# Kernel tuning notes

Measured on AMD Instinct MI355X. Metric: run time of the kernel, lower is better.

## Reference

```python
"""Hybrid bidirectional encoder layer with Hymba-style parallel head groups.

Per layer:
  h = RMSNorm(x)
  z = h @ W_in (one combined projection, columns split between the two mixers)
  x = x + W_out [ DiffAttn(z_da) || BiRWKV7(z_rw) ]
  x = x + SquaredReLU-MLP(RMSNorm(x))
Both request groups run through the same layers with the same parameter arrays.
Inputs:  x_prompt (BATCH, SEQ, D_MODEL), x_sample (DEC_BATCH, DEC_SEQ, D_MODEL), weights.
Outputs: (y_prompt (BATCH, SEQ, D_MODEL), y_sample (DEC_BATCH, DEC_SEQ, D_MODEL)).
"""
import math
import jax
import jax.numpy as jnp
from jax import lax

D_MODEL = 1024
BATCH = 1
SEQ = 16384
DEPTH = 1
DEC_BATCH = 8
DEC_SEQ = 2048

DA_HEADS = 4
DA_HEAD_DIM = 64
DA_V_DIM = 2 * DA_HEAD_DIM
DA_WIDTH = DA_HEADS * DA_V_DIM
RW_WIDTH = D_MODEL - DA_WIDTH
RW_HEAD = 64
RW_HEADS = RW_WIDTH // RW_HEAD
DECAY_LORA = 64
ICLR_LORA = 64
GATE_LORA = 128
D_FF = 4 * D_MODEL
ROPE_THETA = 10000.0
Q_BLOCK = 128
NORM_EPS = 1e-6
LN_X_EPS = 64e-5
DA_QK_COLS = DA_HEADS * 2 * DA_HEAD_DIM
DA_COLS = 2 * DA_QK_COLS + DA_WIDTH
RW_COLS = 3 * RW_WIDTH + DECAY_LORA + ICLR_LORA + GATE_LORA
IN_COLS = DA_COLS + RW_COLS


def rms_norm(x, g, eps=NORM_EPS):
    xf = x.astype(jnp.float32)
    y = xf * lax.rsqrt(jnp.mean(xf * xf, axis=-1, keepdims=True) + eps)
    return (y * g.astype(jnp.float32)).astype(x.dtype)


def rope_tables(seq_len):
    inv_freq = 1.0 / (ROPE_THETA ** (jnp.arange(0, DA_HEAD_DIM, 2, dtype=jnp.float32) / DA_HEAD_DIM))
    ang = jnp.arange(seq_len, dtype=jnp.float32)[:, None] * inv_freq[None, :]
    ang = jnp.concatenate([ang, ang], axis=-1)
    return jnp.cos(ang), jnp.sin(ang)


def apply_rope(x, cos, sin):
    half = DA_HEAD_DIM // 2
    xf = x.astype(jnp.float32)
    rot = jnp.concatenate([-xf[..., half:], xf[..., :half]], axis=-1)
    c = cos[None, :, None, None, :]
    s = sin[None, :, None, None, :]
    return (xf * c + rot * s).astype(x.dtype)


def diff_attention(q, k, v, lam):
    B, S = q.shape[0], q.shape[1]
    nb = S // Q_BLOCK
    scale = DA_HEAD_DIM ** -0.5
    qb = jnp.moveaxis(q.reshape(B, nb, Q_BLOCK, DA_HEADS, 2, DA_HEAD_DIM), 1, 0)

    def one_block(q_blk):
        s = jnp.einsum("bqhcd,bkhcd->bhcqk", q_blk, k, preferred_element_type=jnp.float32) * scale
        p = jax.nn.softmax(s, axis=-1)
        attn = p[:, :, 0] - lam * p[:, :, 1]
        return jnp.einsum("bhqk,bkhe->bqhe", attn.astype(v.dtype), v)

    o = lax.map(one_block, qb)
    return jnp.moveaxis(o, 0, 1).reshape(B, S, DA_HEADS, DA_V_DIM)


def diff_attn_mixer(z, cos, sin, lambda_init, q_norm_g, k_norm_g, lam_q1, lam_k1, lam_q2, lam_k2, subln_g):
    B, S = z.shape[0], z.shape[1]
    q = z[..., :DA_QK_COLS].reshape(B, S, DA_HEADS, 2, DA_HEAD_DIM)
    k = z[..., DA_QK_COLS:2 * DA_QK_COLS].reshape(B, S, DA_HEADS, 2, DA_HEAD_DIM)
    v = z[..., 2 * DA_QK_COLS:].reshape(B, S, DA_HEADS, DA_V_DIM)
    q = apply_rope(rms_norm(q, q_norm_g), cos, sin)
    k = apply_rope(rms_norm(k, k_norm_g), cos, sin)
    lam = (jnp.exp(jnp.sum(lam_q1.astype(jnp.float32) * lam_k1.astype(jnp.float32)))
           - jnp.exp(jnp.sum(lam_q2.astype(jnp.float32) * lam_k2.astype(jnp.float32)))
           + lambda_init)
    o = diff_attention(q, k, v, lam)
    o = rms_norm(o, subln_g) * (1.0 - lambda_init)
    return o.reshape(B, S, DA_WIDTH)


def rwkv7_scan(r, w, k, v, a, b):
    def step(state, inp):
        r_t, w_t, k_t, v_t, a_t, b_t = inp
        sa = jnp.einsum("dbhij,dbhj->dbhi", state, a_t)
        state = (state * w_t[..., None, :] + sa[..., :, None] * b_t[..., None, :]
                 + v_t[..., :, None] * k_t[..., None, :])
        y = jnp.einsum("dbhij,dbhj->dbhi", state, r_t)
        return state, y

    s0 = jnp.zeros(r.shape[1:] + (RW_HEAD,), jnp.float32)
    _, y = lax.scan(step, s0, (r, w, k, v, a, b))
    return y


def rwkv7_mixer(z, mu_prev, mu_next, w0, w_up, a0, a_up, g_up, k_k, k_a, r_k, ln_x_g, ln_x_b):
    B, S = z.shape[0], z.shape[1]
    zf = z.astype(jnp.float32)
    z_prev = jnp.pad(zf[:, :-1], ((0, 0), (1, 0), (0, 0)))
    z_next = jnp.pad(zf[:, 1:], ((0, 0), (0, 1), (0, 0)))
    zf = zf + mu_prev * (z_prev - zf) + mu_next * (z_next - zf)
    o1, o2, o3 = RW_WIDTH, 2 * RW_WIDTH, 3 * RW_WIDTH
    o4 = o3 + DECAY_LORA
    o5 = o4 + ICLR_LORA
    r, k, v = zf[..., :o1], zf[..., o1:o2], zf[..., o2:o3]
    w_dn, a_dn, g_dn = zf[..., o3:o4], zf[..., o4:o5], zf[..., o5:]
    w_log = -jax.nn.softplus(-(w0[:, None, None, :] + jnp.einsum("bsr,drc->dbsc", jnp.tanh(w_dn), w_up))) - 0.5
    decay = jnp.exp(-jnp.exp(w_log))
    a_rate = jax.nn.sigmoid(a0[:, None, None, :] + jnp.einsum("bsr,drc->dbsc", a_dn, a_up))
    g = jnp.einsum("bsr,rc->bsc", jax.nn.sigmoid(g_dn), g_up)

    def heads(t):
        return t.reshape(t.shape[:-1] + (RW_HEADS, RW_HEAD))

    kk = heads(k * k_k)
    kk = kk * lax.rsqrt(jnp.sum(kk * kk, axis=-1, keepdims=True) + 1e-12)
    k_dir = heads(k[None] * (1.0 + (a_rate - 1.0) * k_a))
    a_dir = heads(a_rate)
    decay = heads(decay)
    r_h, v_h = heads(r), heads(v)

    def both(t):
        return jnp.broadcast_to(t[None], (2,) + t.shape)

    def time_major(t):
        t = jnp.stack([t[0], jnp.flip(t[1], axis=1)])
        return jnp.moveaxis(t, 2, 0)

    y = rwkv7_scan(time_major(both(r_h)), time_major(decay), time_major(k_dir),
                   time_major(both(v_h)), time_major(both(-kk)), time_major(kk[None] * a_dir))
    y = jnp.moveaxis(y, 0, 2)
    y = y[0] + jnp.flip(y[1], axis=1)
    mean = jnp.mean(y, axis=-1, keepdims=True)
    var = jnp.mean(jnp.square(y - mean), axis=-1, keepdims=True)
    y = ((y - mean) * lax.rsqrt(var + LN_X_EPS)).reshape(B, S, RW_WIDTH) * ln_x_g + ln_x_b
    bonus = jnp.sum(r_h[None] * k_dir * r_k, axis=-1, keepdims=True) * v_h[None]
    y = y + jnp.sum(bonus, axis=0).reshape(B, S, RW_WIDTH)
    return (y * g).astype(z.dtype)


def encoder_layer(x, cos, sin, lambda_init, norm1_g, w_in, q_norm_g, k_norm_g, lam_q1, lam_k1,
                  lam_q2, lam_k2, subln_g, mu_prev, mu_next, w0, w_up, a0, a_up, g_up, k_k, k_a,
                  r_k, ln_x_g, ln_x_b, w_out, norm2_g, w_ff1, w_ff2):
    h = rms_norm(x, norm1_g)
    z = jnp.einsum("bsd,dc->bsc", h, w_in)
    o_da = diff_attn_mixer(z[..., :DA_COLS], cos, sin, lambda_init, q_norm_g, k_norm_g,
                           lam_q1, lam_k1, lam_q2, lam_k2, subln_g)
    o_rw = rwkv7_mixer(z[..., DA_COLS:], mu_prev, mu_next, w0, w_up, a0, a_up, g_up,
                       k_k, k_a, r_k, ln_x_g, ln_x_b)
    mixed = jnp.concatenate([o_da, o_rw.astype(o_da.dtype)], axis=-1)
    x = x + jnp.einsum("bsc,cd->bsd", mixed, w_out)
    h2 = rms_norm(x, norm2_g)
    u = jax.nn.relu(jnp.einsum("bsd,df->bsf", h2, w_ff1))
    return x + jnp.einsum("bsf,fd->bsd", u * u, w_ff2)


def setup_inputs(seed: int = 0) -> dict:
    key = jax.random.key(seed)
    ks = jax.random.split(key, 32)
    f32 = jnp.float32
    nrm = lambda i, shape: jax.random.normal(ks[i], shape, f32)
    L = DEPTH
    return {
        "x_prompt": nrm(0, (BATCH, SEQ, D_MODEL)),
        "x_sample": nrm(1, (DEC_BATCH, DEC_SEQ, D_MODEL)),
        "norm1_g": 1.0 + 0.02 * nrm(2, (L, D_MODEL)),
        "w_in": nrm(3, (L, D_MODEL, IN_COLS)) * D_MODEL ** -0.5,
        "q_norm_g": 1.0 + 0.02 * nrm(4, (L, DA_HEAD_DIM)),
        "k_norm_g": 1.0 + 0.02 * nrm(5, (L, DA_HEAD_DIM)),
        "lam_q1": 0.1 * nrm(6, (L, DA_HEAD_DIM)),
        "lam_k1": 0.1 * nrm(7, (L, DA_HEAD_DIM)),
        "lam_q2": 0.1 * nrm(8, (L, DA_HEAD_DIM)),
        "lam_k2": 0.1 * nrm(9, (L, DA_HEAD_DIM)),
        "subln_g": 1.0 + 0.02 * nrm(10, (L, DA_V_DIM)),
        "mu_prev": jax.random.uniform(ks[11], (L, RW_COLS), f32, 0.0, 0.5),
        "mu_next": jax.random.uniform(ks[12], (L, RW_COLS), f32, 0.0, 0.5),
        "w0": jax.random.uniform(ks[13], (L, 2, RW_WIDTH), f32, -4.0, 0.0),
        "w_up": 0.5 * nrm(14, (L, 2, DECAY_LORA, RW_WIDTH)) * DECAY_LORA ** -0.5,
        "a0": 0.1 * nrm(15, (L, 2, RW_WIDTH)),
        "a_up": 0.5 * nrm(16, (L, 2, ICLR_LORA, RW_WIDTH)) * ICLR_LORA ** -0.5,
        "g_up": nrm(17, (L, GATE_LORA, RW_WIDTH)) * GATE_LORA ** -0.5,
        "k_k": 0.85 + 0.05 * nrm(18, (L, RW_WIDTH)),
        "k_a": 1.0 + 0.05 * nrm(19, (L, RW_WIDTH)),
        "r_k": 0.1 * nrm(20, (L, RW_HEADS, RW_HEAD)),
        "ln_x_g": 1.0 + 0.02 * nrm(21, (L, RW_WIDTH)),
        "ln_x_b": 0.02 * nrm(22, (L, RW_WIDTH)),
        "w_out": nrm(23, (L, D_MODEL, D_MODEL)) * D_MODEL ** -0.5,
        "norm2_g": 1.0 + 0.02 * nrm(24, (L, D_MODEL)),
        "w_ff1": nrm(25, (L, D_MODEL, D_FF)) * D_MODEL ** -0.5,
        "w_ff2": nrm(26, (L, D_FF, D_MODEL)) * D_FF ** -0.5,
    }


def reference(x_prompt, x_sample, norm1_g, w_in, q_norm_g, k_norm_g, lam_q1, lam_k1, lam_q2,
              lam_k2, subln_g, mu_prev, mu_next, w0, w_up, a0, a_up, g_up, k_k, k_a, r_k,
              ln_x_g, ln_x_b, w_out, norm2_g, w_ff1, w_ff2):
    def run(x):
        cos, sin = rope_tables(x.shape[1])
        for l in range(DEPTH):
            lambda_init = 0.8 - 0.6 * math.exp(-0.3 * l)
            x = encoder_layer(x, cos, sin, lambda_init, norm1_g[l], w_in[l], q_norm_g[l],
                              k_norm_g[l], lam_q1[l], lam_k1[l], lam_q2[l], lam_k2[l],
                              subln_g[l], mu_prev[l], mu_next[l], w0[l], w_up[l], a0[l],
                              a_up[l], g_up[l], k_k[l], k_a[l], r_k[l], ln_x_g[l], ln_x_b[l],
                              w_out[l], norm2_g[l], w_ff1[l], w_ff2[l])
        return x

    y_prompt = run(x_prompt)
    y_sample = run(x_sample)
    return (y_prompt, y_sample)
```

## Files before the change

kernel.hip:

```cpp
#include <hip/hip_runtime.h>
#include <hip/hip_cooperative_groups.h>
#include <cstdio>
#include <cstdint>
namespace cg = cooperative_groups;

#define LAS __attribute__((address_space(3)))
typedef unsigned short bf16_t;
typedef short bf16x8 __attribute__((ext_vector_type(8)));
typedef short s16x4 __attribute__((ext_vector_type(4)));
typedef float f32x4 __attribute__((ext_vector_type(4)));
typedef float f32x16 __attribute__((ext_vector_type(16)));
typedef unsigned u32x4 __attribute__((ext_vector_type(4)));
typedef unsigned u32x2 __attribute__((ext_vector_type(2)));
typedef float f32x2_t __attribute__((ext_vector_type(2)));
typedef __bf16 bf16x2_t __attribute__((ext_vector_type(2)));

constexpr int MTOK = 32768, DM = 1024, ZP = 3328, DFF = 4096;
constexpr int SP = 16384, SS = 2048;
constexpr int ZQ = 0, ZK = 512, ZV = 1024, ZRR = 1536, ZRK = 2048, ZRV = 2560, ZWD = 3072, ZAD = 3136, ZGD = 3200;
constexpr int ZXN2 = 2048;
constexpr float NORM_EPS = 1e-6f, LNX_EPS = 64e-5f;
constexpr float QSCALE = 0.125f * 1.4426950408889634f;
constexpr float LAMBDA_INIT = 0.2f;
constexpr int NCHUNK_P = SP / 64, NCHUNK_S = SS / 64;

constexpr size_t MiB = 1u << 20;
constexpr size_t WS_CTL = 0;
constexpr size_t WS_WIN = 1 * MiB, WS_WOUT = 8 * MiB, WS_W1 = 10 * MiB, WS_W2 = 18 * MiB;
constexpr size_t WS_ROPE = 26 * MiB;
constexpr size_t WS_LORA = 30 * MiB;
constexpr size_t WS_ROWSQ = 31 * MiB;
constexpr size_t WS_BONUS = 33 * MiB;
constexpr size_t WS_Z = 36 * MiB;
constexpr size_t WS_END = 244 * MiB;
static_assert(WS_Z + (size_t)MTOK * ZP * 2 <= WS_END, "ws map");
constexpr size_t SLOT_BYTES = 32768;

__device__ __forceinline__ unsigned cvt_pk_bf16(float lo, float hi) { f32x2_t v = {lo, hi}; bf16x2_t b = __builtin_convertvector(v, bf16x2_t); return __builtin_bit_cast(unsigned, b); }
__device__ __forceinline__ float bf2f(unsigned short u) { return __uint_as_float(((unsigned)u) << 16); }
__device__ __forceinline__ float bflo(unsigned u) { return __uint_as_float(u << 16); }
__device__ __forceinline__ float bfhi(unsigned u) { return __uint_as_float(u & 0xffff0000u); }
__device__ __forceinline__ unsigned short f2bf(float f) { return (unsigned short)(cvt_pk_bf16(f, 0.f) & 0xffffu); }
__device__ __forceinline__ float wave_sum(float v) {
#pragma unroll
    for (int o = 1; o < 64; o <<= 1) v += __shfl_xor(v, o);
    return v;
}
#define LDS_WAIT() asm volatile("s_waitcnt lgkmcnt(0)" ::: "memory")
#define VM_WAIT() asm volatile("s_waitcnt vmcnt(0)" ::: "memory")

namespace pg8 {
constexpr int BM = 256, BK = 64, HALF = 128, HTB = HALF * BK * 2, STAGE_BYTES = 8 * HTB, NXCD = 8, WGM = 8;
__host__ __device__ __forceinline__ int lds_byte(int r, int c) { const int st = (r >> 4) * 2 + (c >> 5), rr = r & 15, cc = c & 31, ob = rr * 64 + cc * 2; return st * 1024 + (ob ^ (((ob >> 9) & 1) << 5)); }
__host__ __device__ __forceinline__ void stage_rc(int b, int& R, int& C) { const int st = b / 1024, sb = b % 1024, swz = sb ^ (((sb >> 9) & 1) << 5); R = (st >> 1) * 16 + swz / 64; C = (st & 1) * 32 + (swz % 64) / 2; }
__host__ __device__ __forceinline__ int perm32(int rho) { const int n = rho >> 4, i = rho & 15; return 8 * (i >> 2) + 4 * n + (i & 3); }
struct Unit { int pm, pn; };
struct Gemm { const char* A; const bf16_t* Bt; int M, N, K; int lda; int jkt; int jbytes; };
struct StaticOrder {
    int nM, nN, nwg, G, c;
    __host__ __device__ void init(int M, int N, int G_, int c_) { nM = M / BM; nN = N / BM; nwg = nM * nN; G = G_; c = c_; }
    __host__ __device__ bool next(int i, Unit& u) const {
        const long L = (long)i * G + c; if (L >= nwg) return false;
        int wgid = (int)L; { const int q = nwg / NXCD, r = nwg % NXCD, xcd = wgid % NXCD, off = wgid / NXCD; wgid = (xcd < r ? xcd * (q + 1) : r * (q + 1) + (xcd - r) * q) + off; }
        const int nig = WGM * nN, gid = wgid / nig, fm = gid * WGM, gsz = (nM - fm) < WGM ? (nM - fm) : WGM;
        u.pm = fm + ((wgid % nig) % gsz); u.pn = (wgid % nig) / gsz; return true;
    }
};

struct EpiZ {
    static constexpr bool PERM = true;
    bf16_t* O; int ldc;
    __device__ __forceinline__ void operator()(const f32x4 (&acc)[2][2][4][2], const Unit& u, int wr, int wc, int fr, int fq) const {
        const int row0 = u.pm * BM + wr * 64 + fr, col0 = u.pn * BM + wc * 32 + 8 * fq;
#pragma unroll
        for (int ai = 0; ai < 2; ++ai)
#pragma unroll
            for (int m = 0; m < 4; ++m) { bf16_t* rowp = O + (size_t)(row0 + ai * HALF + m * 16) * ldc + col0;
#pragma unroll
                for (int bj = 0; bj < 2; ++bj) { const f32x4 v0 = acc[ai][bj][m][0], v1 = acc[ai][bj][m][1];
                    u32x4 w; w.x = cvt_pk_bf16(v0[0], v0[1]); w.y = cvt_pk_bf16(v0[2], v0[3]); w.z = cvt_pk_bf16(v1[0], v1[1]); w.w = cvt_pk_bf16(v1[2], v1[3]);
                    *(u32x4*)(rowp + bj * HALF) = w; } }
    }
};
struct EpiOut {
    static constexpr bool PERM = false;
    const float* xp; const float* xs; float* out; bf16_t* Z; float* rowsq;
    __device__ __forceinline__ void operator()(const f32x4 (&acc)[2][2][4][2], const Unit& u, int wr, int wc, int fr, int fq) const {
        const int col0 = u.pn * BM + wc * 32 + 4 * fq;
#pragma unroll
        for (int ai = 0; ai < 2; ++ai)
#pragma unroll
            for (int m = 0; m < 4; ++m) { const int r = u.pm * BM + ai * HALF + wr * 64 + m * 16 + fr;
                const float* xr = (r < SP ? xp + (size_t)r * DM : xs + (size_t)(r - SP) * DM) + col0; float* orow = out + (size_t)r * DM + col0; bf16_t* zr = Z + (size_t)r * ZP + ZXN2 + col0;
                float ss = 0.f;
#pragma unroll
                for (int bj = 0; bj < 2; ++bj)
#pragma unroll
                    for (int n = 0; n < 2; ++n) { const f32x4 xv = *(const f32x4*)(xr + bj * HALF + n * 16); const f32x4 o = xv + acc[ai][bj][m][n];
                        *(f32x4*)(orow + bj * HALF + n * 16) = o; ss += (o[0] * o[0] + o[1] * o[1]) + (o[2] * o[2] + o[3] * o[3]);
                        u32x2 w; w.x = cvt_pk_bf16(o[0], o[1]); w.y = cvt_pk_bf16(o[2], o[3]); *(u32x2*)(zr + bj * HALF + n * 16) = w; }
                ss += __shfl_xor(ss, 16); ss += __shfl_xor(ss, 32);
                if (fq == 0) rowsq[(size_t)r * 16 + u.pn * 4 + wc] = ss;
                if (m & 1) asm volatile("" ::: "memory"); }
    }
};
struct EpiUp {
    static constexpr bool PERM = true;
    char* H; const float* rowsq; int row_off;
    __device__ __forceinline__ void operator()(const f32x4 (&acc)[2][2][4][2], const Unit& u, int wr, int wc, int fr, int fq) const {
        const int row0 = u.pm * BM + wr * 64 + fr, col0 = u.pn * BM + wc * 32 + 8 * fq;
#pragma unroll
        for (int ai = 0; ai < 2; ++ai)
#pragma unroll
            for (int m = 0; m < 4; ++m) { const int r = row0 + ai * HALF + m * 16; const f32x4* rq = (const f32x4*)(rowsq + (size_t)(row_off + r) * 16);
                const f32x4 q0 = rq[0], q1 = rq[1], q2 = rq[2], q3 = rq[3];
                const float ssum = ((q0[0] + q0[1]) + (q0[2] + q0[3])) + ((q1[0] + q1[1]) + (q1[2] + q1[3])) + ((q2[0] + q2[1]) + (q2[2] + q2[3])) + ((q3[0] + q3[1]) + (q3[2] + q3[3]));
                const float rstd = __builtin_amdgcn_rsqf(ssum * (1.0f / DM) + NORM_EPS);
                char* rowp = H + (size_t)r * 13312;
#pragma unroll
                for (int bj = 0; bj < 2; ++bj) { const int c = col0 + bj * HALF; f32x4 v0 = acc[ai][bj][m][0] * rstd, v1 = acc[ai][bj][m][1] * rstd;
#pragma unroll
                    for (int e = 0; e < 4; ++e) { const float a = fmaxf(v0[e], 0.f), b = fmaxf(v1[e], 0.f); v0[e] = a * a; v1[e] = b * b; }
                    u32x4 w; w.x = cvt_pk_bf16(v0[0], v0[1]); w.y = cvt_pk_bf16(v0[2], v0[3]); w.z = cvt_pk_bf16(v1[0], v1[1]); w.w = cvt_pk_bf16(v1[2], v1[3]);
                    *(u32x4*)(rowp + (size_t)c * 2 + (c >= 2048 ? 2560 : 0)) = w; } }
    }
};
struct EpiDown {
    static constexpr bool PERM = false;
    float* out; int row_off;
    __device__ __forceinline__ void operator()(const f32x4 (&acc)[2][2][4][2], const Unit& u, int wr, int wc, int fr, int fq) const {
        const int col0 = u.pn * BM + wc * 32 + 4 * fq;
#pragma unroll
        for (int ai = 0; ai < 2; ++ai)
#pragma unroll
            for (int m = 0; m < 4; ++m) { const int r = row_off + u.pm * BM + ai * HALF + wr * 64 + m * 16 + fr; float* orow = out + (size_t)r * DM + col0;
#pragma unroll
                for (int bj = 0; bj < 2; ++bj)
#pragma unroll
                    for (int n = 0; n < 2; ++n) { const f32x4 xv = *(const f32x4*)(orow + bj * HALF + n * 16); *(f32x4*)(orow + bj * HALF + n * 16) = xv + acc[ai][bj][m][n]; }
                if (m & 1) asm volatile("" ::: "memory"); }
    }
};

template <class Epi, class Sched, bool ALIGN_EPI>
__device__ __forceinline__ void gemm_phase(LAS unsigned char* lds, const Gemm g, const Sched& S, const Epi& E) {
    int tid_ = threadIdx.x; asm volatile("" : "+v"(tid_));
    const int tid = tid_, wid = __builtin_amdgcn_readfirstlane(tid >> 6), lane = tid & 63, wr = wid >> 2, wc = wid & 3, fr = lane & 15, fq = lane >> 4;
    const int K = g.K, nt = K / BK;
    unsigned voffA[2], voffB[2];
#pragma unroll
    for (int i = 0; i < 2; ++i) { int R, C; stage_rc(tid * 16 + i * 8192, R, C); const int Rb = Epi::PERM ? ((R & ~31) + perm32(R & 31)) : R;
        voffA[i] = (unsigned)(R * g.lda + C * 2); voffB[i] = (unsigned)(Rb * K + C) * 2u; }
    const size_t kstep = (size_t)(BK * 2);
    const size_t hstepA = (size_t)HALF * g.lda, tstepA = 2 * hstepA;
    const size_t hstepB = (size_t)HALF * K * 2, tstepB = 2 * hstepB;
    const unsigned ldsw = (unsigned)wid * 1024u;
    const int aoff = lds_byte(wr * 64 + fr, fq * 8), boff = lds_byte(wc * 32 + fr, fq * 8);
#define PG8_AOFF(kt) ((size_t)(kt) * kstep + ((kt) >= g.jkt ? (size_t)g.jbytes : (size_t)0))
#define PG8_SA(b, h) (((b) * 2 + (h)) * HTB)
#define PG8_SB(b, h) ((4 + (b) * 2 + (h)) * HTB)
#define PG8_STAGE(bufoff, gbase, voff) do { _Pragma("unroll") for (int _i = 0; _i < 2; ++_i) \
        __builtin_amdgcn_global_load_lds((const unsigned*)((const char*)(gbase) + (voff)[_i]), (LAS unsigned*)(lds + (bufoff) + ldsw + _i * 8192), 16, 0, 0); } while (0)
#define PG8_LDA(dst, b, h) do { _Pragma("unroll") for (int m = 0; m < 4; ++m) _Pragma("unroll") for (int k = 0; k < 2; ++k) dst[m][k] = *(const LAS bf16x8*)(lds + PG8_SA(b, h) + aoff + m * 2048 + k * 1024); } while (0)
#define PG8_LDB(dst, b, h) do { _Pragma("unroll") for (int n = 0; n < 2; ++n) _Pragma("unroll") for (int k = 0; k < 2; ++k) dst[n][k] = *(const LAS bf16x8*)(lds + PG8_SB(b, h) + boff + n * 2048 + k * 1024); } while (0)
#define PG8_MMA(ai, bj, At, Bt) do { __builtin_amdgcn_s_setprio(1); _Pragma("unroll") for (int m = 0; m < 4; ++m) _Pragma("unroll") for (int n = 0; n < 2; ++n) _Pragma("unroll") for (int k = 0; k < 2; ++k) \
        acc[ai][bj][m][n] = __builtin_amdgcn_mfma_f32_16x16x32_bf16(Bt[n][k], At[m][k], acc[ai][bj][m][n], 0, 0, 0); __builtin_amdgcn_s_setprio(0); } while (0)
#define PG8_WAIT_V(n) asm volatile("s_waitcnt vmcnt(" #n ")" ::: "memory")
#define PG8_WAIT_L(n) asm volatile("s_waitcnt lgkmcnt(" #n ")" ::: "memory")
#define PG8_BAR __builtin_amdgcn_s_barrier()
#define PG8_SCHED __builtin_amdgcn_sched_barrier(0)
    Unit cur, nxt; int ui = 0;
    if (!S.next(0, cur)) return;
    f32x4 acc[2][2][4][2];
#pragma unroll
    for (int a = 0; a < 2; ++a)
#pragma unroll
        for (int b = 0; b < 2; ++b)
#pragma unroll
            for (int m = 0; m < 4; ++m)
#pragma unroll
                for (int n = 0; n < 2; ++n) acc[a][b][m][n] = (f32x4){0.f, 0.f, 0.f, 0.f};
    bf16x8 At[4][2], B0[2][2], B1[2][2];
    const char* cA = g.A + (size_t)cur.pm * tstepA; const char* cB = (const char*)g.Bt + (size_t)cur.pn * tstepB;
    {
        PG8_STAGE(PG8_SB(0, 0), cB, voffB); PG8_STAGE(PG8_SB(0, 1), cB + hstepB, voffB); PG8_STAGE(PG8_SA(0, 0), cA + PG8_AOFF(0), voffA); PG8_STAGE(PG8_SA(0, 1), cA + hstepA + PG8_AOFF(0), voffA);
        if (wr == 1) PG8_BAR;
        PG8_WAIT_V(2); PG8_BAR;
        PG8_STAGE(PG8_SB(1, 0), cB + kstep, voffB); PG8_STAGE(PG8_SA(1, 0), cA + PG8_AOFF(1), voffA); PG8_STAGE(PG8_SB(1, 1), cB + hstepB + kstep, voffB);
        PG8_WAIT_V(6); PG8_BAR;
    }
    for (;;) {
        const bool has_next = S.next(ui + 1, nxt);
        const char* nA = has_next ? g.A + (size_t)nxt.pm * tstepA : cA; const char* nB = has_next ? (const char*)g.Bt + (size_t)nxt.pn * tstepB : cB;
        for (int t = 0; t < nt; t += 2) {
            const bool last = (t == nt - 2);
            const char* a1 = cA + PG8_AOFF(t + 1);
            const char* a2 = last ? nA + PG8_AOFF(0) : cA + PG8_AOFF(t + 2); const char* b2 = last ? nB : cB + (size_t)(t + 2) * kstep;
            const char* a3 = last ? nA + PG8_AOFF(1) : cA + PG8_AOFF(t + 3); const char* b3 = b2 + kstep;
            PG8_LDB(B0, 0, 0); PG8_LDB(B1, 0, 1); PG8_SCHED; PG8_LDA(At, 0, 0); PG8_STAGE(PG8_SA(1, 1), a1 + hstepA, voffA);
            PG8_WAIT_V(8); PG8_WAIT_L(0); PG8_BAR; PG8_MMA(0, 0, At, B0); PG8_MMA(0, 1, At, B1); PG8_BAR; PG8_SCHED;
            PG8_LDA(At, 0, 1); PG8_STAGE(PG8_SB(0, 0), b2, voffB); PG8_STAGE(PG8_SB(0, 1), b2 + hstepB, voffB); PG8_STAGE(PG8_SA(0, 0), a2, voffA);
            PG8_WAIT_V(8); PG8_WAIT_L(0); PG8_BAR; PG8_MMA(1, 0, At, B0); PG8_MMA(1, 1, At, B1); PG8_BAR; PG8_SCHED;
            PG8_LDB(B0, 1, 0); PG8_LDB(B1, 1, 1); PG8_SCHED; PG8_LDA(At, 1, 0); PG8_STAGE(PG8_SA(0, 1), a2 + hstepA, voffA);
            PG8_WAIT_V(8); PG8_WAIT_L(0); PG8_BAR; PG8_MMA(0, 0, At, B0); PG8_MMA(0, 1, At, B1); PG8_BAR; PG8_SCHED;
            PG8_LDA(At, 1, 1); PG8_STAGE(PG8_SB(1, 0), b3, voffB); PG8_STAGE(PG8_SB(1, 1), b3 + hstepB, voffB); PG8_STAGE(PG8_SA(1, 0), a3, voffA);
            PG8_WAIT_V(8); PG8_WAIT_L(0); PG8_BAR; PG8_MMA(1, 0, At, B0); PG8_MMA(1, 1, At, B1); PG8_BAR; PG8_SCHED;
        }
        if constexpr (ALIGN_EPI) { if (wr == 0) PG8_BAR; }
        E(acc, cur, wr, wc, fr, fq);
        if (!has_next) break;
#pragma unroll
        for (int a = 0; a < 2; ++a)
#pragma unroll
            for (int b = 0; b < 2; ++b)
#pragma unroll
                for (int m = 0; m < 4; ++m)
#pragma unroll
                    for (int n = 0; n < 2; ++n) acc[a][b][m][n] = (f32x4){0.f, 0.f, 0.f, 0.f};
        cur = nxt; cA = nA; cB = nB; ++ui;
        if constexpr (ALIGN_EPI) { if (wr == 1) PG8_BAR; }
    }
    PG8_WAIT_V(0);
    if constexpr (!ALIGN_EPI) { if (wr == 0) PG8_BAR; }
    PG8_BAR;
#undef PG8_AOFF
#undef PG8_SA
#undef PG8_SB
#undef PG8_STAGE
#undef PG8_LDA
#undef PG8_LDB
#undef PG8_MMA
#undef PG8_WAIT_V
#undef PG8_WAIT_L
#undef PG8_BAR
#undef PG8_SCHED
}
}

constexpr int NWAVES = 8, NTHR = 512;
constexpr int LDS_BYTES = 163840;
struct Args {
    const float* in[27]; float* out; unsigned char* ws; int ph_lo, ph_hi;
};
struct Frame {
    LAS unsigned char* lds; int tid, lane, wave, vcu, G;
};
constexpr int PTRS_OFF = LDS_BYTES - 256;
__device__ __forceinline__ const float* inp(LAS unsigned char* lds, int i) { return *(const float* LAS*)(lds + PTRS_OFF + i * 8); }
__device__ __forceinline__ int seq_row0(int q) { return q == 0 ? 0 : SP + (q - 1) * SS; }
__device__ __forceinline__ int seq_len(int q) { return q == 0 ? SP : SS; }

__device__ __forceinline__ void p0_transpose_item(const float* W, int K, int N, bf16_t* WT, const float* kscale, LAS float* scr, int item, int lane) {
    const int nblk = N / 32, kb = item / nblk, nb = item % nblk, k0 = 64 * kb, n0 = 32 * nb;
#pragma unroll 8
    for (int i = 0; i < 32; ++i) { const int kk = 2 * i + (lane >> 5); float v = W[(size_t)(k0 + kk) * N + n0 + (lane & 31)]; if (kscale) v *= kscale[k0 + kk]; scr[kk * 33 + (lane & 31)] = v; }
    LDS_WAIT(); asm volatile("" ::: "memory");
    const int c = lane & 7;
#pragma unroll
    for (int j = 0; j < 4; ++j) { const int n = (lane >> 3) + 8 * j; const LAS float* s = scr + (8 * c) * 33 + n;
        u32x4 o; o.x = cvt_pk_bf16(s[0 * 33], s[1 * 33]); o.y = cvt_pk_bf16(s[2 * 33], s[3 * 33]); o.z = cvt_pk_bf16(s[4 * 33], s[5 * 33]); o.w = cvt_pk_bf16(s[6 * 33], s[7 * 33]);
        *(u32x4*)(WT + (size_t)(n0 + n) * K + k0 + 8 * c) = o; }
    LDS_WAIT(); asm volatile("" ::: "memory");
}
__device__ __forceinline__ void p0_prologue(const Frame& F, const Args& a) {
    LAS float* scr = (LAS float*)(F.lds + F.wave * 16384);
    const int gw = F.vcu * NWAVES + F.wave, NGW = F.G * NWAVES;
    unsigned char* ws = a.ws;
    constexpr int I_IN = (DM / 64) * (ZP / 32), I_O = (DM / 64) * (DM / 32), I_1 = (DM / 64) * (DFF / 32), I_2 = (DFF / 64) * (DM / 32);
    for (int it = gw; it < I_IN + I_O + I_1 + I_2; it += NGW) {
        int r = it;
        if (r < I_IN) { p0_transpose_item(a.in[3], DM, ZP, (bf16_t*)(ws + WS_WIN), nullptr, scr, r, F.lane); continue; } r -= I_IN;
        if (r < I_O) { p0_transpose_item(a.in[23], DM, DM, (bf16_t*)(ws + WS_WOUT), nullptr, scr, r, F.lane); continue; } r -= I_O;
        if (r < I_1) { p0_transpose_item(a.in[25], DM, DFF, (bf16_t*)(ws + WS_W1), a.in[24], scr, r, F.lane); continue; } r -= I_1;
        p0_transpose_item(a.in[26], DFF, DM, (bf16_t*)(ws + WS_W2), nullptr, scr, r, F.lane);
    }
    bf16_t* XN = (bf16_t*)a.out; const float* g1 = a.in[2];
    for (int m = gw; m < MTOK; m += NGW) {
        const float* xrow = m < SP ? a.in[0] + (size_t)m * DM : a.in[1] + (size_t)(m - SP) * DM;
        const f32x4* xr = (const f32x4*)xrow + F.lane; f32x4 v[4]; float s = 0.f;
#pragma unroll
        for (int j = 0; j < 4; ++j) { v[j] = xr[64 * j]; s += (v[j][0] * v[j][0] + v[j][1] * v[j][1]) + (v[j][2] * v[j][2] + v[j][3] * v[j][3]); }
        const float rstd = 1.0f / sqrtf(wave_sum(s) * (1.f / DM) + NORM_EPS);
        u32x2* o8 = (u32x2*)(XN + (size_t)m * DM) + F.lane;
#pragma unroll
        for (int j = 0; j < 4; ++j) { const f32x4 gv = ((const f32x4*)g1)[F.lane + 64 * j]; u32x2 w; w.x = cvt_pk_bf16(v[j][0] * rstd * gv[0], v[j][1] * rstd * gv[1]); w.y = cvt_pk_bf16(v[j][2] * rstd * gv[2], v[j][3] * rstd * gv[3]); o8[64 * j] = w; }
    }
    const int gt = F.vcu * NTHR + F.tid, NGT = F.G * NTHR;
    float* rope = (float*)(ws + WS_ROPE);
    for (int e = gt; e < SP * 32; e += NGT) { const int pos = e >> 5, i = e & 31;
        const float invf = 1.0f / powf(10000.0f, (float)(2 * i) / 64.0f); const float ang = (float)pos * invf; float sn, cs; sincosf(ang, &sn, &cs);
        rope[2 * e] = cs; rope[2 * e + 1] = sn; }
    bf16_t* wupT = (bf16_t*)(ws + WS_LORA); bf16_t* aupT = wupT + 2 * 512 * 64; bf16_t* gupT = aupT + 2 * 512 * 64;
    for (int e = gt; e < 2 * 512 * 64; e += NGT) { const int d = e >> 15, c = (e >> 6) & 511, r = e & 63;
        wupT[e] = f2bf(a.in[14][((size_t)d * 64 + r) * 512 + c]); aupT[e] = f2bf(a.in[16][((size_t)d * 64 + r) * 512 + c]); }
    for (int e = gt; e < 512 * 128; e += NGT) { const int c = e >> 7, r = e & 127; gupT[e] = f2bf(a.in[17][(size_t)r * 512 + c]); }
}

__device__ __forceinline__ void qk_prep(const Frame& F, const Args& a) {
    const int gw = F.vcu * NWAVES + F.wave, NGW = F.G * NWAVES;
    bf16_t* Z = (bf16_t*)(a.ws + WS_Z); const float* rope = (const float*)(a.ws + WS_ROPE);
    const int g = F.lane >> 2, qd = F.lane & 3;
    const float* gain = (g < 8) ? a.in[4] : a.in[5];
    float glo[8], ghi[8];
#pragma unroll
    for (int j = 0; j < 8; ++j) { glo[j] = gain[8 * qd + j]; ghi[j] = gain[32 + 8 * qd + j]; }
    const float osc = (g < 8) ? QSCALE : 1.0f;
    for (int m = gw; m < MTOK; m += NGW) {
        const int pos = m < SP ? m : ((m - SP) & (SS - 1));
        bf16_t* p = Z + (size_t)m * ZP + g * 64 + 8 * qd;
        const u32x4 lo4 = *(const u32x4*)p, hi4 = *(const u32x4*)(p + 32);
        float lo[8], hi[8];
#pragma unroll
        for (int j = 0; j < 4; ++j) { lo[2 * j] = bflo(lo4[j]); lo[2 * j + 1] = bfhi(lo4[j]); hi[2 * j] = bflo(hi4[j]); hi[2 * j + 1] = bfhi(hi4[j]); }
        float ss = 0.f;
#pragma unroll
        for (int j = 0; j < 8; ++j) ss += lo[j] * lo[j] + hi[j] * hi[j];
        ss += __shfl_xor(ss, 1); ss += __shfl_xor(ss, 2);
        const float rstd = 1.0f / sqrtf(ss * (1.f / 64.f) + NORM_EPS);
        const f32x4* rp = (const f32x4*)(rope + ((size_t)pos * 32 + 8 * qd) * 2);
        float ol[8], oh[8];
#pragma unroll
        for (int j2 = 0; j2 < 4; ++j2) { const f32x4 cs = rp[j2];
#pragma unroll
            for (int e = 0; e < 2; ++e) { const int j = 2 * j2 + e; const float c = cs[2 * e], s = cs[2 * e + 1]; const float l = lo[j] * rstd * glo[j], h = hi[j] * rstd * ghi[j];
                ol[j] = (l * c - h * s) * osc; oh[j] = (h * c + l * s) * osc; } }
        u32x4 wl, wh;
#pragma unroll
        for (int j = 0; j < 4; ++j) { wl[j] = cvt_pk_bf16(ol[2 * j], ol[2 * j + 1]); wh[j] = cvt_pk_bf16(oh[2 * j], oh[2 * j + 1]); }
        *(u32x4*)p = wl; *(u32x4*)(p + 32) = wh;
    }
}

namespace att {
constexpr int KSLOT = 8192, VSLOT = 16384, NKS = 4, NVS = 3;
constexpr int L_K = 0, L_V = NKS * KSLOT, L_WS = L_V + NVS * VSLOT, L_ST = L_WS + NWAVES * 256, L_END = L_ST + NWAVES * 8192;
static_assert(L_END <= PTRS_OFF, "attention lds");
__device__ __forceinline__ int crow(int r, int hi) { return (r & 3) + 8 * (r >> 2) + 4 * hi; }
__device__ __forceinline__ void glds16(const void* gsrc, unsigned lds_dst) { unsigned keep;
    asm volatile("s_mov_b32 %0, m0\n\ts_mov_b32 m0, %2\n\ts_nop 0\n\tglobal_load_lds_dwordx4 %1, off\n\ts_mov_b32 m0, %0" : "=&s"(keep) : "v"(gsrc), "s"(lds_dst) : "memory"); }
typedef short v4i16_t __attribute__((ext_vector_type(4)));
typedef const LAS char* lds_cptr;
__device__ __forceinline__ s16x4 vtr(lds_cptr p) { return __builtin_bit_cast(s16x4, __builtin_amdgcn_ds_read_tr16_b64_v4i16((LAS v4i16_t*)p)); }
#define SBAR() __builtin_amdgcn_sched_barrier(0)
#define WAIT_BAR(N) asm volatile("s_waitcnt vmcnt(" #N ") lgkmcnt(0)\n\ts_barrier" ::: "memory")
__device__ __forceinline__ void kload8(bf16x8* kf, lds_cptr kp) {
    kf[0] = *(const LAS bf16x8*)(kp);        kf[1] = *(const LAS bf16x8*)(kp + 512);
    kf[2] = *(const LAS bf16x8*)(kp + 2048); kf[3] = *(const LAS bf16x8*)(kp + 2560);
    kf[4] = *(const LAS bf16x8*)(kp + 4096); kf[5] = *(const LAS bf16x8*)(kp + 4608);
    kf[6] = *(const LAS bf16x8*)(kp + 6144); kf[7] = *(const LAS bf16x8*)(kp + 6656);
}
__device__ __forceinline__ void kload2(bf16x8* kf, lds_cptr kp, int j) { kf[2 * j] = *(const LAS bf16x8*)(kp + j * 2048); kf[2 * j + 1] = *(const LAS bf16x8*)(kp + j * 2048 + 512); }

__device__ __forceinline__ void attn_unit(int row0, int S, int h, int qb, bf16_t* Z, LAS unsigned char* shm, float lam, const float* subln_g) {
    int tid_ = threadIdx.x; asm volatile("" : "+v"(tid_));
    const int tid = tid_, lane = tid & 63, r32 = lane & 31, hi = lane >> 5; const int wid = __builtin_amdgcn_readfirstlane(tid >> 6);
    const unsigned lds0 = (unsigned)(uintptr_t)shm;
    LAS float* wsf = (LAS float*)(shm + L_WS) + wid * 64;
    LAS bf16_t* stash = (LAS bf16_t*)(shm + L_ST) + wid * 4096;
    const int NT = S / 64;
    const size_t qrow = (size_t)(row0 + qb * 256 + wid * 32);
    const lds_cptr shm3 = (lds_cptr)shm;
    const lds_cptr kp0 = shm3 + L_K + hi * 1024 + r32 * 16;
    const lds_cptr vp0 = shm3 + L_V + ((lane >> 4) & 1) * 32 + (lane & 3) * 8 + (4 * hi + ((lane & 15) >> 2)) * 64;
    f32x16 o[4];
#pragma unroll 1
    for (int c = 0; c < 2; ++c) {
        const bf16_t* Qw = Z + qrow * ZP + ZQ + h * 128 + c * 64;
        const bf16_t* Kh = Z + (size_t)row0 * ZP + ZK + h * 128 + c * 64;
        const bf16_t* Vh = Z + (size_t)row0 * ZP + ZV + h * 128;
        const int p0 = 2 * wid, p1 = 2 * wid + 1;
        const unsigned koff = (unsigned)(lane * ZP + wid * 8) * 2u;
        const unsigned voff0 = (unsigned)((16 * (p0 & 3) + (lane >> 2)) * ZP + (p0 >> 2) * 32 + (lane & 3) * 8) * 2u;
        const unsigned voff1 = (unsigned)((16 * (p1 & 3) + (lane >> 2)) * ZP + (p1 >> 2) * 32 + (lane & 3) * 8) * 2u;
        const unsigned kdst = lds0 + L_K + wid * 1024, vdst0 = lds0 + L_V + p0 * 1024, vdst1 = lds0 + L_V + p1 * 1024;
#define DMA_K(t, si) glds16((const char*)(Kh + (size_t)(t) * 64 * ZP) + koff, (unsigned)__builtin_amdgcn_readfirstlane(kdst + (si) * KSLOT))
#define DMA_V(t, si) do { const char* vb_ = (const char*)(Vh + (size_t)(t) * 64 * ZP); glds16(vb_ + voff0, (unsigned)__builtin_amdgcn_readfirstlane(vdst0 + (si) * VSLOT)); glds16(vb_ + voff1, (unsigned)__builtin_amdgcn_readfirstlane(vdst1 + (si) * VSLOT)); } while (0)
        DMA_K(0, 0); DMA_V(0, 0); DMA_K(1, 1);
        bf16x8 qr[4];
#pragma unroll
        for (int d0 = 0; d0 < 4; ++d0) qr[d0] = *(const bf16x8*)(Qw + (size_t)r32 * ZP + d0 * 16 + hi * 8);
#pragma unroll
        for (int d0 = 0; d0 < 4; ++d0) o[d0] = f32x16{};
        float l_reg = 0.f;
        bf16x8 kf[4];
        f32x16 pA0, pA1, pB0, pB1;
        int i_prev = 0, i_cur = 0, i_next = 1;
        int k_cur = 0, k_next = 1;
#define ROT() do { i_prev = i_cur; i_cur = i_next; i_next = (i_next == NVS - 1) ? 0 : i_next + 1; k_cur = k_next; k_next = (k_next + 1) & 3; } while (0)
#define KFRAG(slot, i) (*(const LAS bf16x8*)(kp0 + (slot) * KSLOT + ((i) >> 1) * 2048 + ((i) & 1) * 512))
        DMA_K(2, 2);
        WAIT_BAR(4);
        {
            const lds_cptr kb = kp0;
            pA0 = f32x16{}; pA1 = f32x16{};
#pragma unroll
            for (int d0 = 0; d0 < 4; ++d0) { const bf16x8 b0 = *(const LAS bf16x8*)(kb + d0 * 2048), b1 = *(const LAS bf16x8*)(kb + d0 * 2048 + 512);
                pA0 = __builtin_amdgcn_mfma_f32_32x32x16_bf16(b0, qr[d0], pA0, 0, 0, 0); pA1 = __builtin_amdgcn_mfma_f32_32x32x16_bf16(b1, qr[d0], pA1, 0, 0, 0); }
#pragma unroll
            for (int r = 0; r < 16; ++r) { pA0[r] = __builtin_amdgcn_exp2f(pA0[r]); pA1[r] = __builtin_amdgcn_exp2f(pA1[r]); }
        }
        WAIT_BAR(0);
        DMA_K(3, 3); DMA_V(1, 1);
        ROT();
        kf[0] = KFRAG(k_cur, 0); kf[1] = KFRAG(k_cur, 1); kf[2] = KFRAG(k_cur, 2); kf[3] = KFRAG(k_cur, 3);
        WAIT_BAR(3);
        s16x4 vlo[4], vhi[4]; u32x4 pw0, pw1, pw2, pw3;
#define PKW(P, B) cvt_pk_bf16(P[B], P[B + 1])
#define PAF(k) __builtin_bit_cast(bf16x8, pw##k)
#define VFR(i) (bf16x8){vlo[i][0], vlo[i][1], vlo[i][2], vlo[i][3], vhi[i][0], vhi[i][1], vhi[i][2], vhi[i][3]}
#define PIN(x) asm volatile("" : "+v"(x))
#define EX(v) __builtin_amdgcn_exp2f(v)
#define VRD(slot, f) do { vlo[slot] = vtr(vp_ + (((f) & 3) * 4096 + ((f) >> 2) * 1024)); vhi[slot] = vtr(vp_ + (((f) & 3) * 4096 + ((f) >> 2) * 1024 + 512)); } while (0)
#define GAPA(MF, LDX, A0, A1, A2, A3, W0, W1, PW) do { MF; LDX; sacc += A0; sacc += A1; sacc += A2; sacc += A3; PIN(sacc); W0; W1; PIN(PW); SBAR(); } while (0)
#define GAPB(MF, LDX, X, B) do { MF; LDX; X[B] = EX(X[B]); X[B + 1] = EX(X[B + 1]); PIN(X); SBAR(); } while (0)
#define PVM(f) o[(f) & 3] = __builtin_amdgcn_mfma_f32_32x32x16_bf16(__builtin_bit_cast(bf16x8, (f) < 4 ? pw0 : (f) < 8 ? pw1 : (f) < 12 ? pw2 : pw3), VFR((f) & 3), o[(f) & 3], 0, 0, 0)
#define NOP_ do { } while (0)
#define STEP(C0, C1, P0, P1, t, GK, GV, GL) do { SBAR(); \
        const lds_cptr vp_ = vp0 + i_prev * VSLOT; \
        float sacc = (P0[0] + P0[1]); \
        GAPA(C0 = __builtin_amdgcn_mfma_f32_32x32x16_bf16(kf[0], qr[0], (f32x16){}, 0, 0, 0), kf[0] = KFRAG(k_cur, 4), P0[2], P0[3], P0[4], P0[5],     pw0[0] = PKW(P0, 0), pw0[1] = PKW(P0, 2), pw0); \
        GAPA(C1 = __builtin_amdgcn_mfma_f32_32x32x16_bf16(kf[1], qr[0], (f32x16){}, 0, 0, 0), kf[1] = KFRAG(k_cur, 5), P0[6], P0[7], P0[8], P0[9],     pw0[2] = PKW(P0, 4), pw0[3] = PKW(P0, 6), pw0); \
        GAPA(C0 = __builtin_amdgcn_mfma_f32_32x32x16_bf16(kf[2], qr[1], C0, 0, 0, 0),         kf[2] = KFRAG(k_cur, 6), P0[10], P0[11], P0[12], P0[13], pw1[0] = PKW(P0, 8), pw1[1] = PKW(P0, 10), pw1); \
        GAPA(C1 = __builtin_amdgcn_mfma_f32_32x32x16_bf16(kf[3], qr[1], C1, 0, 0, 0),         kf[3] = KFRAG(k_cur, 7), P0[14], P0[15], P1[0], P1[1],   pw1[2] = PKW(P0, 12), pw1[3] = PKW(P0, 14), pw1); \
        GAPA(C0 = __builtin_amdgcn_mfma_f32_32x32x16_bf16(kf[0], qr[2], C0, 0, 0, 0),         VRD(0, 0), P1[2], P1[3], P1[4], P1[5],     pw2[0] = PKW(P1, 0), pw2[1] = PKW(P1, 2), pw2); \
        GAPA(C1 = __builtin_amdgcn_mfma_f32_32x32x16_bf16(kf[1], qr[2], C1, 0, 0, 0),         VRD(1, 1), P1[6], P1[7], P1[8], P1[9],     pw2[2] = PKW(P1, 4), pw2[3] = PKW(P1, 6), pw2); \
        GAPA(C0 = __builtin_amdgcn_mfma_f32_32x32x16_bf16(kf[2], qr[3], C0, 0, 0, 0),         VRD(2, 2), P1[10], P1[11], P1[12], P1[13], pw3[0] = PKW(P1, 8), pw3[1] = PKW(P1, 10), pw3); \
        GAPA(C1 = __builtin_amdgcn_mfma_f32_32x32x16_bf16(kf[3], qr[3], C1, 0, 0, 0),         VRD(3, 3), P1[14], P1[15], 0.f, 0.f,       pw3[2] = PKW(P1, 12), pw3[3] = PKW(P1, 14), pw3); \
        l_reg += sacc; \
        if (GK) { DMA_K((t) + 3, (k_cur + 3) & 3); } if (GV) { DMA_V((t) + 1, i_next); } \
        SBAR(); \
        GAPB(PVM(0), VRD(0, 4), C0, 0);   GAPB(PVM(1), VRD(1, 5), C0, 2);   GAPB(PVM(2), VRD(2, 6), C0, 4);    GAPB(PVM(3), VRD(3, 7), C0, 6); \
        GAPB(PVM(4), VRD(0, 8), C0, 8);   GAPB(PVM(5), VRD(1, 9), C0, 10);  GAPB(PVM(6), VRD(2, 10), C0, 12);  GAPB(PVM(7), VRD(3, 11), C0, 14); \
        GAPB(PVM(8), VRD(0, 12), C1, 0);  GAPB(PVM(9), VRD(1, 13), C1, 2);  GAPB(PVM(10), VRD(2, 14), C1, 4);  GAPB(PVM(11), VRD(3, 15), C1, 6); \
        GAPB(PVM(12), if (GL) kf[0] = KFRAG(k_next, 0), C1, 8);  GAPB(PVM(13), if (GL) kf[1] = KFRAG(k_next, 1), C1, 10); \
        GAPB(PVM(14), if (GL) kf[2] = KFRAG(k_next, 2), C1, 12); GAPB(PVM(15), if (GL) kf[3] = KFRAG(k_next, 3), C1, 14); \
        } while (0)
        int t = 1;
#pragma unroll 1
        for (; t + 5 < NT; t += 2) {
            STEP(pB0, pB1, pA0, pA1, t, true, true, true);     WAIT_BAR(3); ROT();
            STEP(pA0, pA1, pB0, pB1, t + 1, true, true, true); WAIT_BAR(3); ROT();
        }
#define ENDW(tt) do { if ((tt) + 3 < NT) { WAIT_BAR(3); } else if ((tt) + 2 < NT) { WAIT_BAR(2); } else { WAIT_BAR(0); } } while (0)
#pragma unroll 1
        for (; t + 1 < NT; t += 2) {
            STEP(pB0, pB1, pA0, pA1, t, (t + 3 < NT), (t + 1 < NT), (t + 1 < NT));         ENDW(t);     ROT();
            STEP(pA0, pA1, pB0, pB1, t + 1, (t + 4 < NT), (t + 2 < NT), (t + 2 < NT));     ENDW(t + 1); ROT();
        }
        STEP(pB0, pB1, pA0, pA1, NT - 1, false, false, false);
        {
            float sacc = pB0[0] + pB0[1];
#pragma unroll
            for (int r = 2; r < 16; ++r) sacc += pB0[r];
#pragma unroll
            for (int r = 0; r < 16; ++r) sacc += pB1[r];
            l_reg += sacc;
            pw0 = (u32x4){PKW(pB0, 0), PKW(pB0, 2), PKW(pB0, 4), PKW(pB0, 6)}; pw1 = (u32x4){PKW(pB0, 8), PKW(pB0, 10), PKW(pB0, 12), PKW(pB0, 14)};
            pw2 = (u32x4){PKW(pB1, 0), PKW(pB1, 2), PKW(pB1, 4), PKW(pB1, 6)}; pw3 = (u32x4){PKW(pB1, 8), PKW(pB1, 10), PKW(pB1, 12), PKW(pB1, 14)};
            const lds_cptr vp_ = vp0 + i_cur * VSLOT;
            VRD(0, 0); VRD(1, 1); VRD(2, 2); VRD(3, 3); PVM(0); PVM(1); PVM(2); PVM(3);
            VRD(0, 4); VRD(1, 5); VRD(2, 6); VRD(3, 7); PVM(4); PVM(5); PVM(6); PVM(7);
            VRD(0, 8); VRD(1, 9); VRD(2, 10); VRD(3, 11); PVM(8); PVM(9); PVM(10); PVM(11);
            VRD(0, 12); VRD(1, 13); VRD(2, 14); VRD(3, 15); PVM(12); PVM(13); PVM(14); PVM(15);
        }
#undef DMA_K
#undef DMA_V
#undef ROT
#undef PKW
#undef PAF
#undef VFR
#undef PIN
#undef EX
#undef VRD
#undef GAPA
#undef GAPB
#undef KFRAG
#undef NOP_
#undef PVM
#undef STEP
#undef ENDW
        { auto rr = __builtin_amdgcn_permlane32_swap(__float_as_uint(l_reg), __float_as_uint(l_reg), false, false); l_reg = __uint_as_float(rr[0]) + __uint_as_float(rr[1]); }
        if (hi == 0) wsf[r32] = l_reg;
        LDS_WAIT();
        float rli[16];
#pragma unroll
        for (int r = 0; r < 16; ++r) rli[r] = 1.0f / wsf[crow(r, hi)];
        if (c == 0) {
#pragma unroll
            for (int d0 = 0; d0 < 4; ++d0)
#pragma unroll
                for (int r = 0; r < 16; ++r) stash[(d0 * 16 + r) * 64 + lane] = f2bf(o[d0][r] * rli[r]);
            LDS_WAIT();
        } else {
#pragma unroll
            for (int d0 = 0; d0 < 4; ++d0)
#pragma unroll
                for (int r = 0; r < 16; ++r) o[d0][r] = bf2f(stash[(d0 * 16 + r) * 64 + lane]) - lam * (o[d0][r] * rli[r]);
            LDS_WAIT(); asm volatile("" ::: "memory");
#pragma unroll
            for (int d0 = 0; d0 < 4; ++d0)
#pragma unroll
                for (int r = 0; r < 16; ++r) stash[crow(r, hi) * 128 + d0 * 32 + r32] = f2bf(o[d0][r]);
            LDS_WAIT(); asm volatile("" ::: "memory");
            bf16_t* Ow = Z + qrow * ZP + ZQ + h * 128;
#pragma unroll
            for (int i = 0; i < 4; ++i) { const int row = i * 8 + (lane >> 3), ch = lane & 7;
                const u32x4 w0 = *(const LAS u32x4*)(stash + row * 128 + ch * 16), w1 = *(const LAS u32x4*)(stash + row * 128 + ch * 16 + 8);
                float v[16];
#pragma unroll
                for (int j = 0; j < 4; ++j) { v[2 * j] = bflo(w0[j]); v[2 * j + 1] = bfhi(w0[j]); v[8 + 2 * j] = bflo(w1[j]); v[9 + 2 * j] = bfhi(w1[j]); }
                float ss = 0.f;
#pragma unroll
                for (int j = 0; j < 16; ++j) ss += v[j] * v[j];
                ss += __shfl_xor(ss, 1); ss += __shfl_xor(ss, 2); ss += __shfl_xor(ss, 4);
                const float rs = (1.0f - LAMBDA_INIT) / sqrtf(ss * (1.f / 128.f) + NORM_EPS);
                u32x4 x0, x1;
#pragma unroll
                for (int j = 0; j < 4; ++j) { x0[j] = cvt_pk_bf16(v[2 * j] * rs * subln_g[ch * 16 + 2 * j], v[2 * j + 1] * rs * subln_g[ch * 16 + 2 * j + 1]);
                                              x1[j] = cvt_pk_bf16(v[8 + 2 * j] * rs * subln_g[ch * 16 + 8 + 2 * j], v[9 + 2 * j] * rs * subln_g[ch * 16 + 9 + 2 * j]); }
                *(u32x4*)(Ow + (size_t)row * ZP + ch * 16) = x0; *(u32x4*)(Ow + (size_t)row * ZP + ch * 16 + 8) = x1; }
            LDS_WAIT();
        }
        asm volatile("s_waitcnt vmcnt(0) lgkmcnt(0)\n\ts_barrier" ::: "memory");
    }
}
#undef SBAR
#undef WAIT_BAR
}

namespace rw {
constexpr int P = 144, MAT = 64 * P;
constexpr int O_AT = 0, O_RT = MAT, O_BT = 2 * MAT, O_KT = 3 * MAT, O_ATT = 4 * MAT, O_VT = 5 * MAT, O_BHT = 6 * MAT, O_KHT = 7 * MAT;
constexpr int O_LAB = 8 * MAT, O_LAK = 9 * MAT, O_ARB = 10 * MAT, O_ARK = 11 * MAT, O_XT = 12 * MAT, O_ABT = 13 * MAT, O_U0T = 14 * MAT;
constexpr int O_LABD = 15 * MAT, O_TII = O_LABD + 4096, O_WC = O_TII + 2048, O_GSUM = O_WC + 256, O_END = O_GSUM + 2048;
constexpr int O_ZS = 0;
constexpr int O_TW = O_LAB, O_ADN = O_LAK, O_WL = O_ARB, O_AR = O_XT, PF = 272;
static_assert(O_END <= LDS_BYTES && 64 * PF <= 2 * MAT, "rwkv lds");
__device__ __forceinline__ int crow(int r, int hi) { return (r & 3) + 8 * (r >> 2) + 4 * hi; }
__device__ __forceinline__ float sigmoidf_(float x) { return 1.0f / (1.0f + __expf(-x)); }
__device__ __forceinline__ void load10(const bf16_t* zc, int t_lo, int S, float (&z)[10]) {
#pragma unroll
    for (int i = 0; i < 10; ++i) { const int t = t_lo - 1 + i; z[i] = (t >= 0 && t < S) ? bf2f(zc[(size_t)t * ZP]) : 0.f; }
}
__device__ __forceinline__ float tshift(const float (&z)[10], int u, float mp, float mn) { const float c = z[u + 1]; return c + mp * (z[u] - c) + mn * (z[u + 2] - c); }
__device__ __forceinline__ f32x16 mm_ll(const LAS unsigned char* A, int rowA, const LAS unsigned char* B, int rowB, f32x16 acc, int r32, int hi) {
#pragma unroll
    for (int ks = 0; ks < 4; ++ks) { const bf16x8 a = *(const LAS bf16x8*)(A + (rowA + r32) * P + (16 * ks + 8 * hi) * 2), b = *(const LAS bf16x8*)(B + (rowB + r32) * P + (16 * ks + 8 * hi) * 2);
        acc = __builtin_amdgcn_mfma_f32_32x32x16_bf16(a, b, acc, 0, 0, 0); }
    return acc;
}
__device__ __forceinline__ void store_native(unsigned char* dst, const f32x16& acc, int lane) {
    u32x4 w0, w1;
#pragma unroll
    for (int q = 0; q < 4; ++q) { w0[q] = cvt_pk_bf16(acc[2 * q], acc[2 * q + 1]); w1[q] = cvt_pk_bf16(acc[8 + 2 * q], acc[9 + 2 * q]); }
    *(u32x4*)(dst + lane * 32) = w0; *(u32x4*)(dst + lane * 32 + 16) = w1;
}
__device__ __forceinline__ void st4(LAS unsigned char* p, float a, float b, float c, float d) { u32x2 w; w.x = cvt_pk_bf16(a, b); w.y = cvt_pk_bf16(c, d); *(LAS u32x2*)p = w; }

__device__ __forceinline__ void s1_item(const Frame& F, const Args& a, int d, int q, int h, int ck, unsigned char* slot) {
    LAS unsigned char* L = F.lds;
    int lane_ = F.lane; asm volatile("" : "+v"(lane_));
    const int lane = lane_, w = F.wave, tid = w * 64 + lane, r32 = lane & 31, hi = lane >> 5;
    const int j = lane, tg = w;
    const int row0 = seq_row0(q), S = seq_len(q), t0 = ck * 64;
    const bf16_t* Zs = (const bf16_t*)(a.ws + WS_Z) + (size_t)row0 * ZP;
    const int t_lo = d == 0 ? t0 + 8 * tg : t0 + 56 - 8 * tg;
    const int tau0 = 8 * tg;
#define TAU(u) (d == 0 ? tau0 + (u) : tau0 + 7 - (u))
    const float* mup = inp(L, 11); const float* mun = inp(L, 12);
    const int ch = h * 64 + j;
    {
#pragma unroll 1
        for (int c = tid; c < 66 * 5 * 8; c += NTHR) { const int seg = c >> 3, part = c & 7, row = seg / 5, grp = seg - row * 5, t = t0 - 1 + row;
            const int colb = grp < 3 ? ZRR + grp * 512 + h * 64 : (grp == 3 ? ZWD : ZAD);
            u32x4 v = {0u, 0u, 0u, 0u}; if (t >= 0 && t < S) v = *(const u32x4*)(Zs + (size_t)t * ZP + colb + part * 8);
            *(LAS u32x4*)(L + O_ZS + (grp * 66 + row) * P + part * 16) = v; }
    }
    __syncthreads();
    const LAS unsigned char* zsb = L + O_ZS + (t_lo - t0) * P + j * 2;
#define LD10(z, g) do { _Pragma("unroll") for (int i_ = 0; i_ < 10; ++i_) z[i_] = bf2f(*(const LAS bf16_t*)(zsb + ((g) * 66 + i_) * P)); } while (0)
    {
        float zw[10], za[10]; LD10(zw, 3); LD10(za, 4);
        const float mpw = mup[ZWD - ZRR + j], mnw = mun[ZWD - ZRR + j], mpa = mup[ZAD - ZRR + j], mna = mun[ZAD - ZRR + j];
#pragma unroll
        for (int u = 0; u < 8; ++u) { const int tau = TAU(u);
            *(LAS bf16_t*)(L + O_TW + tau * P + j * 2) = f2bf(tanhf(tshift(zw, u, mpw, mnw)));
            *(LAS bf16_t*)(L + O_ADN + tau * P + j * 2) = f2bf(tshift(za, u, mpa, mna)); }
    }
    __syncthreads();
    {
        const int which = w >> 2, mt = (w >> 1) & 1, nt = w & 1;
        const bf16_t* WT = (const bf16_t*)(a.ws + WS_LORA) + (which ? 2 * 512 * 64 : 0) + ((size_t)d * 512 + h * 64 + 32 * mt + r32) * 64;
        const LAS unsigned char* B = L + (which ? O_ADN : O_TW);
        f32x16 acc = f32x16{};
#pragma unroll
        for (int ks = 0; ks < 4; ++ks) { const bf16x8 av = *(const bf16x8*)(WT + 16 * ks + 8 * hi), bv = *(const LAS bf16x8*)(B + (32 * nt + r32) * P + (16 * ks + 8 * hi) * 2);
            acc = __builtin_amdgcn_mfma_f32_32x32x16_bf16(av, bv, acc, 0, 0, 0); }
        const float* bias = (which ? inp(L, 15) : inp(L, 13)) + d * 512 + h * 64 + 32 * mt;
        LAS unsigned char* O = L + (which ? O_AR : O_WL) + (32 * nt + r32) * PF;
#pragma unroll
        for (int g = 0; g < 4; ++g) { const int jj = 8 * g + 4 * hi; const f32x4 bv = *(const f32x4*)(bias + jj);
            *(LAS f32x4*)(O + (32 * mt + jj) * 4) = (f32x4){acc[4 * g] + bv[0], acc[4 * g + 1] + bv[1], acc[4 * g + 2] + bv[2], acc[4 * g + 3] + bv[3]}; }
    }
    __syncthreads();
    float aa[8], bb[8], rr[8], kd[8], vv[8], ld[8];
    {
        float zr[10], zk[10], zv[10]; LD10(zr, 0); LD10(zk, 1); LD10(zv, 2);
        const float mpr = mup[ch], mnr = mun[ch], mpk = mup[512 + ch], mnk = mun[512 + ch], mpv = mup[1024 + ch], mnv = mun[1024 + ch];
        const float kkc = inp(L, 18)[ch], kac = inp(L, 19)[ch], rkc = inp(L, 20)[ch];
        float* bon = (float*)(a.ws + WS_BONUS) + ((size_t)d * MTOK + row0) * 8 + h;
#pragma unroll
        for (int u = 0; u < 8; ++u) { const int tau = TAU(u);
            const float wl = *(const LAS float*)(L + O_WL + tau * PF + j * 4), ar = *(const LAS float*)(L + O_AR + tau * PF + j * 4);
            ld[u] = -0.6065306597126334f * sigmoidf_(wl); const float arate = sigmoidf_(ar);
            rr[u] = tshift(zr, u, mpr, mnr); const float k0 = tshift(zk, u, mpk, mnk); vv[u] = tshift(zv, u, mpv, mnv);
            const float kkr = k0 * kkc; const float ssq = wave_sum(kkr * kkr); const float kkn = kkr * (1.0f / sqrtf(ssq + 1e-12f));
            kd[u] = k0 * (1.0f + (arate - 1.0f) * kac); aa[u] = -kkn; bb[u] = kkn * arate;
            const float bsum = wave_sum(rr[u] * kd[u] * rkc);
            if (lane == 0) bon[(size_t)(t_lo + u) * 8] = bsum; }
        float tot = 0.f;
#pragma unroll
        for (int u = 0; u < 8; ++u) tot += ld[u];
        *(LAS float*)(L + O_GSUM + tg * 256 + j * 4) = tot;
    }
    __syncthreads();
    {
        float pre = 0.f, cC = 0.f;
#pragma unroll
        for (int g = 0; g < 8; ++g) { const float s = *(const LAS float*)(L + O_GSUM + g * 256 + j * 4); cC += s; if (g < tg) pre += s; }
        float tot = 0.f;
#pragma unroll
        for (int u = 0; u < 8; ++u) tot += ld[u];
        float At[8], Vt[8], Bh[8], Kh[8]; float pf = 0.f;
#pragma unroll
        for (int u = 0; u < 8; ++u) { pf += ld[u]; const int tau = TAU(u);
            const float cl = pre + (d == 0 ? pf : tot - pf + ld[u]);
            const float e_m1 = __expf(cl - ld[u]), e_p = __expf(cl), e_n = __expf(-cl), e_c = __expf(cC - cl);
            At[u] = aa[u] * e_m1; Vt[u] = vv[u]; Bh[u] = bb[u] * e_c; Kh[u] = kd[u] * e_c;
            *(LAS bf16_t*)(L + O_AT + tau * P + j * 2) = f2bf(At[u]); *(LAS bf16_t*)(L + O_RT + tau * P + j * 2) = f2bf(rr[u] * e_p);
            *(LAS bf16_t*)(L + O_BT + tau * P + j * 2) = f2bf(bb[u] * e_n); *(LAS bf16_t*)(L + O_KT + tau * P + j * 2) = f2bf(kd[u] * e_n); }
#define PK8(dst, X) do { u32x4 w_; _Pragma("unroll") for (int k = 0; k < 4; ++k) { const float x0 = d == 0 ? X[2 * k] : X[7 - 2 * k], x1 = d == 0 ? X[2 * k + 1] : X[6 - 2 * k]; w_[k] = cvt_pk_bf16(x0, x1); } \
            *(LAS u32x4*)(L + (dst) + j * P + tau0 * 2) = w_; } while (0)
        PK8(O_ATT, At); PK8(O_VT, Vt); PK8(O_BHT, Bh); PK8(O_KHT, Kh);
#undef PK8
        if (tg == 0) *(LAS float*)(L + O_WC + j * 4) = __expf(cC);
    }
    __syncthreads();
#pragma unroll
    for (int i = 0; i < 2; ++i) {
        const int ti = 2 * w + i, ms = ti >> 2, nl = ti & 3;
        const int sb = 32 * (ms & 1), tb = 32 * (nl & 1);
        f32x16 acc = f32x16{};
        acc = mm_ll(L + (ms < 2 ? O_BT : O_KT), sb, L + (nl < 2 ? O_AT : O_RT), tb, acc, r32, hi);
        const bool incl = nl >= 2; const int dst = ms < 2 ? (nl < 2 ? O_LAB : O_ARB) : (nl < 2 ? O_LAK : O_ARK);
        const int t = tb + r32;
#pragma unroll
        for (int g = 0; g < 4; ++g) { const int s0 = sb + 8 * g + 4 * hi; float v[4];
#pragma unroll
            for (int e = 0; e < 4; ++e) { const int s = s0 + e; v[e] = (incl ? (s <= t) : (s < t)) ? acc[4 * g + e] : 0.f; }
            st4(L + dst + t * P + s0 * 2, v[0], v[1], v[2], v[3]);
            if (dst == O_LAB && (s0 >> 4) == (t >> 4)) *(LAS f32x4*)(L + O_LABD + (((t >> 4) * 16 + (t & 15)) * 16 + (s0 & 15)) * 4) = (f32x4){v[0], v[1], v[2], v[3]}; }
    }
    __syncthreads();
    if (w < 4) {
        const int mt = w >> 1, nt = w & 1; f32x16 acc = f32x16{};
        acc = mm_ll(L + O_LAK, 32 * mt, L + O_VT, 32 * nt, acc, r32, hi);
#pragma unroll
        for (int g = 0; g < 4; ++g) st4(L + O_XT + (32 * nt + r32) * P + (32 * mt + 8 * g + 4 * hi) * 2, acc[4 * g], acc[4 * g + 1], acc[4 * g + 2], acc[4 * g + 3]);
    } else if (w == 7) {
        const int blk = lane >> 4, cc = lane & 15; float x[16];
#pragma unroll
        for (int t = 0; t < 16; ++t) { float s = (t == cc) ? 1.f : 0.f; const LAS float* lr = (const LAS float*)(L + O_LABD + ((blk * 16 + t) * 16) * 4);
#pragma unroll
            for (int k = 0; k < t; ++k) s += lr[k] * x[k];
            x[t] = s; *(LAS bf16_t*)(L + O_TII + ((blk * 16 + t) * 16 + cc) * 2) = f2bf(s); }
    }
    __syncthreads();
    {
        const int c16 = lane & 15, q4 = lane >> 4;
        const LAS unsigned char* RT = L + (w < 4 ? O_ATT : O_XT) + (16 * (w & 3) + c16) * P;
        LAS unsigned char* OT = L + (w < 4 ? O_ABT : O_U0T) + (16 * (w & 3) + c16) * P;
        const LAS unsigned char* LA = L + O_LAB + c16 * P;
#define RHS(i) ({ const u32x2 r_ = *(const LAS u32x2*)(RT + (16 * (i) + 4 * q4) * 2); (f32x4){bflo(r_.x), bfhi(r_.x), bflo(r_.y), bfhi(r_.y)}; })
#define AFR(i, k1, k2) ({ const u32x2 lo_ = *(const LAS u32x2*)(LA + 16 * (i) * P + (16 * (k1) + 4 * q4) * 2); u32x2 hi_ = {0u, 0u}; if ((k2) >= 0) hi_ = *(const LAS u32x2*)(LA + 16 * (i) * P + (16 * ((k2) < 0 ? 0 : (k2)) + 4 * q4) * 2); \
        __builtin_bit_cast(bf16x8, (u32x4){lo_.x, lo_.y, hi_.x, hi_.y}); })
#define TFR(i) ({ const u32x2 lo_ = *(const LAS u32x2*)(L + O_TII + (((i) * 16 + c16) * 16 + 4 * q4) * 2); __builtin_bit_cast(bf16x8, (u32x4){lo_.x, lo_.y, 0u, 0u}); })
#define BFR(U1, U2) __builtin_bit_cast(bf16x8, (u32x4){cvt_pk_bf16(U1[0], U1[1]), cvt_pk_bf16(U1[2], U1[3]), cvt_pk_bf16(U2[0], U2[1]), cvt_pk_bf16(U2[2], U2[3])})
#define MF16(A_, B_, C_) __builtin_amdgcn_mfma_f32_16x16x32_bf16(A_, B_, C_, 0, 0, 0)
        const f32x4 zero4 = {0.f, 0.f, 0.f, 0.f};
        f32x4 U0 = MF16(TFR(0), BFR(RHS(0), zero4), zero4);
        f32x4 Z1 = MF16(AFR(1, 0, -1), BFR(U0, zero4), RHS(1));
        f32x4 U1 = MF16(TFR(1), BFR(Z1, zero4), zero4);
        f32x4 Z2 = MF16(AFR(2, 0, 1), BFR(U0, U1), RHS(2));
        f32x4 U2 = MF16(TFR(2), BFR(Z2, zero4), zero4);
        f32x4 Z3 = MF16(AFR(3, 0, 1), BFR(U0, U1), RHS(3));
        Z3 = MF16(AFR(3, 2, -1), BFR(U2, zero4), Z3);
        f32x4 U3 = MF16(TFR(3), BFR(Z3, zero4), zero4);
        st4(OT + (0 + 4 * q4) * 2, U0[0], U0[1], U0[2], U0[3]); st4(OT + (16 + 4 * q4) * 2, U1[0], U1[1], U1[2], U1[3]);
        st4(OT + (32 + 4 * q4) * 2, U2[0], U2[1], U2[2], U2[3]); st4(OT + (48 + 4 * q4) * 2, U3[0], U3[1], U3[2], U3[3]);
#undef RHS
#undef AFR
#undef TFR
#undef BFR
#undef MF16
    }
    __syncthreads();
    {
        const int mt = (w >> 1) & 1, nt = w & 1;
        if (w < 4) {
            f32x16 acc = f32x16{};
            acc = mm_ll(L + O_ABT, 32 * mt, L + O_BHT, 32 * nt, acc, r32, hi);
            if (mt == nt) { const float wc = *(const LAS float*)(L + O_WC + (32 * nt + r32) * 4);
#pragma unroll
                for (int r = 0; r < 16; ++r) if (crow(r, hi) == r32) acc[r] += wc; }
            store_native(slot + (mt * 2 + nt) * 2048, acc, lane);
            f32x16 rb;
#pragma unroll
            for (int g = 0; g < 4; ++g) { const u32x2 r_ = *(const LAS u32x2*)(L + O_RT + (32 * nt + r32) * P + (32 * mt + 8 * g + 4 * hi) * 2);
                rb[4 * g] = bflo(r_.x); rb[4 * g + 1] = bfhi(r_.x); rb[4 * g + 2] = bflo(r_.y); rb[4 * g + 3] = bfhi(r_.y); }
            rb = mm_ll(L + O_ABT, 32 * mt, L + O_ARB, 32 * nt, rb, r32, hi);
            store_native(slot + 16384 + (mt * 2 + nt) * 2048, rb, lane);
        } else {
            f32x16 acc = f32x16{};
            acc = mm_ll(L + O_BHT, 32 * mt, L + O_U0T, 32 * nt, acc, r32, hi);
            acc = mm_ll(L + O_KHT, 32 * mt, L + O_VT, 32 * nt, acc, r32, hi);
            store_native(slot + 8192 + (mt * 2 + nt) * 2048, acc, lane);
            f32x16 y0 = f32x16{};
            y0 = mm_ll(L + O_ARB, 32 * mt, L + O_U0T, 32 * nt, y0, r32, hi);
            y0 = mm_ll(L + O_ARK, 32 * mt, L + O_VT, 32 * nt, y0, r32, hi);
            store_native(slot + 24576 + (mt * 2 + nt) * 2048, y0, lane);
        }
    }
    __syncthreads();
#undef TAU
#undef LD10
}

__device__ __forceinline__ void s23_chain_wg(const Frame& F, const Args& a, int d, int q, int h, const unsigned char* slots  ) {
    LAS unsigned char* L = F.lds;
    const int lane = F.lane, w = F.wave, r32 = lane & 31, hi = lane >> 5, icb = w & 1;
    const int row0 = seq_row0(q), NC = seq_len(q) / 64;
    bf16_t* Zy = (bf16_t*)(a.ws + WS_Z) + (size_t)row0 * ZP + (d == 0 ? ZRR : ZRK) + h * 64 + 32 * icb + r32;
    f32x16 X0 = f32x16{}, X1 = f32x16{};
    const bool loader = w >= 4, compute = w < 2;
#define CKOF(cc) (d == 0 ? (cc) : NC - 1 - (cc))
#define S23_DMA(cc) do { const unsigned char* src_ = slots + (size_t)CKOF(cc) * SLOT_BYTES + (w - 4) * 8192 + lane * 16; LAS unsigned char* dst_ = L + ((cc) & 3) * 32768 + (w - 4) * 8192; \
        _Pragma("unroll") for (int p_ = 0; p_ < 8; ++p_) __builtin_amdgcn_global_load_lds((const unsigned*)(src_ + p_ * 1024), (LAS unsigned*)(dst_ + p_ * 1024), 16, 0, 0); } while (0)
#define UNPK(dst, w0, w1) do { _Pragma("unroll") for (int q_ = 0; q_ < 4; ++q_) { dst[2 * q_] = bflo(w0[q_]); dst[2 * q_ + 1] = bfhi(w0[q_]); dst[8 + 2 * q_] = bflo(w1[q_]); dst[9 + 2 * q_] = bfhi(w1[q_]); } } while (0)
    if (loader) { S23_DMA(0); if (NC > 1) S23_DMA(1); if (NC > 2) S23_DMA(2); }
#pragma unroll 1
    for (int cc = 0; cc < NC; ++cc) {
        if (loader) { const int later = NC - 1 - cc;
            if (later >= 2) asm volatile("s_waitcnt vmcnt(16)" ::: "memory"); else if (later == 1) asm volatile("s_waitcnt vmcnt(8)" ::: "memory"); else asm volatile("s_waitcnt vmcnt(0)" ::: "memory"); }
        asm volatile("s_waitcnt lgkmcnt(0)\n\ts_barrier" ::: "memory");
        if (loader) { if (cc + 3 < NC) S23_DMA(cc + 3); }
        if (compute) {
            const LAS unsigned char* sl = L + (cc & 3) * 32768 + lane * 32;
            const int ck = CKOF(cc);
            bf16x8 xb[2][2];
#pragma unroll
            for (int s = 0; s < 2; ++s) {
                xb[0][s] = __builtin_bit_cast(bf16x8, (u32x4){cvt_pk_bf16(X0[8 * s], X0[8 * s + 1]), cvt_pk_bf16(X0[8 * s + 2], X0[8 * s + 3]), cvt_pk_bf16(X0[8 * s + 4], X0[8 * s + 5]), cvt_pk_bf16(X0[8 * s + 6], X0[8 * s + 7])});
                xb[1][s] = __builtin_bit_cast(bf16x8, (u32x4){cvt_pk_bf16(X1[8 * s], X1[8 * s + 1]), cvt_pk_bf16(X1[8 * s + 2], X1[8 * s + 3]), cvt_pk_bf16(X1[8 * s + 4], X1[8 * s + 5]), cvt_pk_bf16(X1[8 * s + 6], X1[8 * s + 7])}); }
            u32x4 dw[2][2];
#pragma unroll
            for (int t = 0; t < 2; ++t) { dw[t][0] = *(const LAS u32x4*)(sl + 8192 + (t * 2 + icb) * 2048); dw[t][1] = *(const LAS u32x4*)(sl + 8192 + (t * 2 + icb) * 2048 + 16); }
            f32x16 N0, N1;
            UNPK(N0, dw[0][0], dw[0][1]); UNPK(N1, dw[1][0], dw[1][1]);
#pragma unroll
            for (int rb = 0; rb < 2; ++rb)
#pragma unroll
                for (int s = 0; s < 2; ++s) {
                    N0 = __builtin_amdgcn_mfma_f32_32x32x16_bf16(*(const LAS bf16x8*)(sl + (rb * 2 + 0) * 2048 + s * 16), xb[rb][s], N0, 0, 0, 0);
                    N1 = __builtin_amdgcn_mfma_f32_32x32x16_bf16(*(const LAS bf16x8*)(sl + (rb * 2 + 1) * 2048 + s * 16), xb[rb][s], N1, 0, 0, 0); }
            u32x4 yw[2][2];
#pragma unroll
            for (int t = 0; t < 2; ++t) { yw[t][0] = *(const LAS u32x4*)(sl + 24576 + (t * 2 + icb) * 2048); yw[t][1] = *(const LAS u32x4*)(sl + 24576 + (t * 2 + icb) * 2048 + 16); }
            f32x16 Y0, Y1;
            UNPK(Y0, yw[0][0], yw[0][1]); UNPK(Y1, yw[1][0], yw[1][1]);
#pragma unroll
            for (int rb = 0; rb < 2; ++rb)
#pragma unroll
                for (int s = 0; s < 2; ++s) {
                    Y0 = __builtin_amdgcn_mfma_f32_32x32x16_bf16(*(const LAS bf16x8*)(sl + 16384 + (rb * 2 + 0) * 2048 + s * 16), xb[rb][s], Y0, 0, 0, 0);
                    Y1 = __builtin_amdgcn_mfma_f32_32x32x16_bf16(*(const LAS bf16x8*)(sl + 16384 + (rb * 2 + 1) * 2048 + s * 16), xb[rb][s], Y1, 0, 0, 0); }
            X0 = N0; X1 = N1;
            const long rs = d == 0 ? (long)ZP : -(long)ZP;
            bf16_t* pa = Zy + (size_t)(ck * 64 + (d == 0 ? 4 * hi : 63 - 4 * hi)) * ZP; bf16_t* pb = pa + 32 * rs;
#pragma unroll
            for (int g = 0; g < 4; ++g) {
#pragma unroll
                for (int e = 0; e < 4; ++e) { pa[e * rs] = f2bf(Y0[4 * g + e]); pb[e * rs] = f2bf(Y1[4 * g + e]); }
                pa += 8 * rs; pb += 8 * rs; asm volatile("" : "+v"(pa), "+v"(pb));
            }
        }
    }
    asm volatile("s_waitcnt vmcnt(0) lgkmcnt(0)\n\ts_barrier" ::: "memory");
#undef UNPK
#undef S23_DMA
#undef CKOF
}

__device__ __forceinline__ void post_item(const Frame& F, const Args& a, int q, int h, int blk) {
    LAS unsigned char* L = F.lds; constexpr int PS = 272, O_SG = 0, O_G = 64 * PS;
    const int lane = F.lane, w = F.wave, r32 = lane & 31, hi = lane >> 5, j = lane, tg = w;
    const int row0 = seq_row0(q), S = seq_len(q), t_lo = blk * 64 + 8 * tg;
    bf16_t* Zs = (bf16_t*)(a.ws + WS_Z) + (size_t)row0 * ZP;
    const float* mup = inp(L, 11); const float* mun = inp(L, 12);
    {
        float z0[10], z1[10]; load10(Zs + ZGD + j, t_lo, S, z0); load10(Zs + ZGD + 64 + j, t_lo, S, z1);
        const float mp0 = mup[ZGD - ZRR + j], mn0 = mun[ZGD - ZRR + j], mp1 = mup[ZGD - ZRR + 64 + j], mn1 = mun[ZGD - ZRR + 64 + j];
#pragma unroll
        for (int u = 0; u < 8; ++u) { *(LAS bf16_t*)(L + O_SG + (8 * tg + u) * PS + j * 2) = f2bf(sigmoidf_(tshift(z0, u, mp0, mn0)));
                                      *(LAS bf16_t*)(L + O_SG + (8 * tg + u) * PS + (64 + j) * 2) = f2bf(sigmoidf_(tshift(z1, u, mp1, mn1))); }
    }
    __syncthreads();
    if (w < 4) {
        const int mt = w >> 1, nt = w & 1;
        const bf16_t* GT = (const bf16_t*)(a.ws + WS_LORA) + 4 * 512 * 64 + ((size_t)h * 64 + 32 * mt + r32) * 128;
        f32x16 acc = f32x16{};
#pragma unroll
        for (int ks = 0; ks < 8; ++ks) { const bf16x8 av = *(const bf16x8*)(GT + 16 * ks + 8 * hi), bv = *(const LAS bf16x8*)(L + O_SG + (32 * nt + r32) * PS + (16 * ks + 8 * hi) * 2);
            acc = __builtin_amdgcn_mfma_f32_32x32x16_bf16(av, bv, acc, 0, 0, 0); }
#pragma unroll
        for (int g = 0; g < 4; ++g) *(LAS f32x4*)(L + O_G + (32 * nt + r32) * PS + (32 * mt + 8 * g + 4 * hi) * 4) = (f32x4){acc[4 * g], acc[4 * g + 1], acc[4 * g + 2], acc[4 * g + 3]};
    }
    __syncthreads();
    {
        const int ch = h * 64 + j;
        float zv[10]; load10(Zs + ZRV + ch, t_lo, S, zv);
        const float mpv = mup[1024 + ch], mnv = mun[1024 + ch], lg = inp(L, 21)[ch], lb = inp(L, 22)[ch];
        const float* bon0 = (const float*)(a.ws + WS_BONUS) + (size_t)row0 * 8 + h; const float* bon1 = bon0 + (size_t)MTOK * 8;
#pragma unroll
        for (int u = 0; u < 8; ++u) { const int t = t_lo + u;
            const float y = bf2f(Zs[(size_t)t * ZP + ZRR + ch]) + bf2f(Zs[(size_t)t * ZP + ZRK + ch]);
            const float mean = wave_sum(y) * (1.f / 64.f); const float dv = y - mean; const float var = wave_sum(dv * dv) * (1.f / 64.f);
            const float yn = dv * (1.0f / sqrtf(var + LNX_EPS)) * lg + lb;
            const float bsum = bon0[(size_t)t * 8] + bon1[(size_t)t * 8];
            const float g = *(const LAS float*)(L + O_G + (8 * tg + u) * PS + j * 4);
            Zs[(size_t)t * ZP + ZRR + ch] = f2bf((yn + bsum * tshift(zv, u, mpv, mnv)) * g); }
    }
    __syncthreads();
}
}


#define XB_TMO      128
#define XB_XCNT(j)  (256  + 64 * (j))
#define XB_XSUB(j)  (1280 + 64 * (j))
#define XB_XGEN(j)  (2304 + 64 * (j))
#define XB_TOP      3328
#define XB_TOPGEN   3392
#define XCD_BAR_WORDS 3456
#define XB_SPIN_CAP (1u << 20)
constexpr size_t CTL_ZERO_BYTES = 16384;
__device__ __forceinline__ unsigned xb_ld(unsigned* p)              { return __hip_atomic_load(p, __ATOMIC_RELAXED, __HIP_MEMORY_SCOPE_AGENT); }
__device__ __forceinline__ unsigned xb_add(unsigned* p, unsigned v) { return __hip_atomic_fetch_add(p, v, __ATOMIC_RELAXED, __HIP_MEMORY_SCOPE_AGENT); }
__device__ __forceinline__ unsigned xb_xcc_id() { return (unsigned)__builtin_amdgcn_s_getreg((3 << 11) | 20) & 0xFu; }
#define XB_SPIN(cond, bar) do { unsigned _sp = 0; while (cond) { __builtin_amdgcn_s_sleep(1); \
    if ((++_sp & 255u) == 0u) { if (xb_ld(&(bar)[XB_TMO])) break; if (_sp > XB_SPIN_CAP) { atomicAdd(&(bar)[XB_TMO], 1u); break; } } } } while (0)
struct XcdBarrier { unsigned* bar; unsigned x; volatile LAS unsigned* st; };
__device__ __forceinline__ XcdBarrier xcd_barrier_post(unsigned* bar, volatile LAS unsigned* st) {
    XcdBarrier b; b.bar = bar; b.x = xb_xcc_id(); b.st = st;
    if (threadIdx.x == 0) (void)xb_add(&bar[XB_XCNT(b.x)], 1u);
    return b;
}
__device__ __forceinline__ void xcd_barrier_complete(unsigned* bar, unsigned x, unsigned& nloc, unsigned& nx) {
    const unsigned G = gridDim.x * gridDim.y * gridDim.z;
    unsigned sum, cnt, mine, sp = 0u;
    for (;;) {
        sum = 0u; cnt = 0u; mine = 0u;
#pragma unroll
        for (unsigned j = 0; j < 16; ++j) { const unsigned c = xb_ld(&bar[XB_XCNT(j)]); sum += c; cnt += (c > 0u) ? 1u : 0u; mine = (j == x) ? c : mine; }
        if (sum == G) break;
        __builtin_amdgcn_s_sleep(1);
        if ((++sp & 255u) == 0u) { if (xb_ld(&bar[XB_TMO])) break; if (sp > XB_SPIN_CAP) { atomicAdd(&bar[XB_TMO], 1u); break; } }
    }
    nloc = mine > 0u ? mine : 1u; nx = cnt > 0u ? cnt : 1u;
}
__device__ __forceinline__ void xcd_barrier(const XcdBarrier& b) {
    asm volatile("s_waitcnt vmcnt(0)" ::: "memory");
    __syncthreads();
    if (threadIdx.x == 0) {
        unsigned* bar = b.bar;
        __builtin_amdgcn_s_waitcnt(0);
        unsigned nloc = b.st[0], nx = b.st[1];
        if (nloc == 0u) { xcd_barrier_complete(bar, b.x, nloc, nx); b.st[0] = nloc; b.st[1] = nx; }
        const unsigned old = xb_add(&bar[XB_XSUB(b.x)], 1u);
        const unsigned gen = old / nloc;
        if (old + 1u == (gen + 1u) * nloc) {
            __builtin_amdgcn_fence(__ATOMIC_RELEASE, "agent");
            asm volatile("s_waitcnt vmcnt(0)" ::: "memory");
            const unsigned og = xb_add(&bar[XB_TOP], 1u);
            const unsigned tg = og / nx;
            if (og + 1u == (tg + 1u) * nx) xb_add(&bar[XB_TOPGEN], 1u);
            else XB_SPIN(xb_ld(&bar[XB_TOPGEN]) == tg, bar);
            __builtin_amdgcn_fence(__ATOMIC_ACQUIRE, "agent");
            xb_add(&bar[XB_XGEN(b.x)], 1u);
            asm volatile("s_waitcnt vmcnt(0)" ::: "memory");
        } else {
            XB_SPIN(xb_ld(&bar[XB_XGEN(b.x)]) == gen, bar);
            __builtin_amdgcn_fence(__ATOMIC_ACQUIRE, "agent");
            asm volatile("s_waitcnt vmcnt(0)" ::: "memory");
        }
    }
    __syncthreads();
}

#ifndef ONE_LAUNCH
#define ONE_LAUNCH 1
#endif
#ifndef USE_CG
#define USE_CG 0
#endif
constexpr int NPHASE = 10;
constexpr int NOJUMP = 1 << 30;
template <int LO, int HI>
__global__ void __launch_bounds__(NTHR, 2) fwd_kernel(Args a) {
    extern __shared__ __attribute__((aligned(16))) unsigned char lds_raw[];
    Frame F; F.lds = (LAS unsigned char*)lds_raw; F.tid = threadIdx.x; F.lane = F.tid & 63; F.wave = __builtin_amdgcn_readfirstlane(F.tid >> 6);
    F.G = gridDim.x; { const int bx = blockIdx.x; F.vcu = (F.G % 8 == 0) ? (bx % 8) * (F.G / 8) + bx / 8 : bx; }
    unsigned char* ws = a.ws; bf16_t* Z = (bf16_t*)(ws + WS_Z);
    unsigned char* slots = (unsigned char*)a.out;
    if (F.tid == 0) {
#pragma unroll
        for (int i = 0; i < 27; ++i) *(const float* LAS*)(F.lds + PTRS_OFF + i * 8) = a.in[i];
        *(volatile LAS unsigned*)(F.lds + PTRS_OFF + 224) = 0u; *(volatile LAS unsigned*)(F.lds + PTRS_OFF + 228) = 0u;
    }
    __syncthreads();
#if ONE_LAUNCH && !USE_CG
    const XcdBarrier bar = xcd_barrier_post((unsigned*)(ws + WS_CTL), (volatile LAS unsigned*)(F.lds + PTRS_OFF + 224));
#endif
#if ONE_LAUNCH
#if USE_CG
#define SEAM(k) do { if constexpr ((k) + 1 < HI) { cg::this_grid().sync(); } } while (0)
#define RSYNC() cg::this_grid().sync()
#else
#define SEAM(k) do { if constexpr ((k) + 1 < HI) { xcd_barrier(bar); } } while (0)
#define RSYNC() xcd_barrier(bar)
#endif
#else
#define SEAM(k) do { } while (0)
#define RSYNC() do { } while (0)
#endif
#define IN(k) (LO <= (k) && (k) < HI)
    if constexpr (IN(0)) { p0_prologue(F, a); SEAM(0); }
    if constexpr (IN(1)) { pg8::Gemm g{(const char*)a.out, (const bf16_t*)(ws + WS_WIN), MTOK, ZP, DM, DM * 2, NOJUMP, 0}; pg8::StaticOrder S; S.init(MTOK, ZP, F.G, (int)blockIdx.x);
        pg8::EpiZ E{Z, ZP}; pg8::gemm_phase<pg8::EpiZ, pg8::StaticOrder, true>(F.lds, g, S, E); SEAM(1); }
    if constexpr (IN(2)) { qk_prep(F, a);
#pragma unroll 1
        for (int rnd = 0; rnd < 2; ++rnd) {
            for (int it = F.vcu; it < 4096; it += F.G) {
                int d, q, h, ck; if (rnd == 0) { ck = it & 255; h = (it >> 8) & 7; d = it >> 11; q = 0; } else { ck = it & 31; h = (it >> 5) & 7; q = 1 + ((it >> 8) & 7); d = it >> 11; }
                rw::s1_item(F, a, d, q, h, ck, slots + (size_t)it * SLOT_BYTES); }
            RSYNC();
            {
                const int nchain = rnd == 0 ? 16 : 128;
                for (int chain = F.vcu; chain < nchain; chain += F.G) { int d, q, h, nc;
                    if (rnd == 0) { d = chain >> 3; h = chain & 7; q = 0; nc = 256; } else { h = chain & 7; q = 1 + ((chain >> 3) & 7); d = chain >> 6; nc = 32; }
                    rw::s23_chain_wg(F, a, d, q, h, slots + (size_t)chain * nc * SLOT_BYTES); } }
            if (rnd == 0) RSYNC();
        }
        SEAM(2); }
    if constexpr (IN(3)) { for (int it = F.vcu; it < 4096; it += F.G) { if (it < 2048) rw::post_item(F, a, 0, it >> 8, it & 255); else { const int r = it - 2048; rw::post_item(F, a, 1 + (r >> 8), (r >> 5) & 7, r & 31); } }
        SEAM(3); }
    if constexpr (IN(4)) {
        float lam; { const float p1 = wave_sum(a.in[6][F.lane] * a.in[7][F.lane]), p2 = wave_sum(a.in[8][F.lane] * a.in[9][F.lane]); lam = __expf(p1) - __expf(p2) + LAMBDA_INIT; }
        for (int v = F.vcu; v < 256; v += F.G) {
            att::attn_unit(0, SP, v >> 6, v & 63, Z, F.lds, lam, a.in[10]);
            att::attn_unit(SP + (v >> 5) * SS, SS, (v >> 3) & 3, v & 7, Z, F.lds, lam, a.in[10]); }
        SEAM(4); }
    if constexpr (IN(5)) { pg8::Gemm g{(const char*)Z, (const bf16_t*)(ws + WS_WOUT), MTOK, DM, DM, ZP * 2, 8, 2048}; pg8::StaticOrder S; S.init(MTOK, DM, F.G, (int)blockIdx.x);
        pg8::EpiOut E{a.in[0], a.in[1], a.out, Z, (float*)(ws + WS_ROWSQ)}; pg8::gemm_phase<pg8::EpiOut, pg8::StaticOrder, true>(F.lds, g, S, E); SEAM(5); }
#define FFN_UP(k, half) if constexpr (IN(k)) { pg8::Gemm g{(const char*)(Z + (size_t)(half) * 16384 * ZP + ZXN2), (const bf16_t*)(ws + WS_W1), 16384, DFF, DM, ZP * 2, NOJUMP, 0}; pg8::StaticOrder S; S.init(16384, DFF, F.G, (int)blockIdx.x); \
        pg8::EpiUp E{(char*)(ws + WS_Z), (const float*)(ws + WS_ROWSQ), (half) * 16384}; pg8::gemm_phase<pg8::EpiUp, pg8::StaticOrder, true>(F.lds, g, S, E); SEAM(k); }
#define FFN_DN(k, half) if constexpr (IN(k)) { pg8::Gemm g{(const char*)(ws + WS_Z), (const bf16_t*)(ws + WS_W2), 16384, DM, DFF, 13312, 32, 2560}; pg8::StaticOrder S; S.init(16384, DM, F.G, (int)blockIdx.x); \
        pg8::EpiDown E{a.out, (half) * 16384}; pg8::gemm_phase<pg8::EpiDown, pg8::StaticOrder, true>(F.lds, g, S, E); SEAM(k); }
    FFN_UP(6, 0) FFN_DN(7, 0) FFN_UP(8, 1) FFN_DN(9, 1)
#undef FFN_UP
#undef FFN_DN
#undef IN
#undef SEAM
#undef RSYNC
}

extern "C" void kernel_launch(void* const* d_in, const int* in_sizes, int n_in, void* d_out, int out_size, void* d_ws, size_t ws_size, hipStream_t stream) {
    static int grid = 0;
    if (grid == 0) {
        if (n_in != 27 || out_size != MTOK * DM || ws_size < WS_END) { fprintf(stderr, "kernel_launch: unexpected shapes (n_in %d out %d ws %zu)\n", n_in, out_size, ws_size); grid = -1; return; }
        int dev = 0, cus = 0; (void)hipGetDevice(&dev); (void)hipDeviceGetAttribute(&cus, hipDeviceAttributeMultiprocessorCount, dev);
        bool ok = true;
#if ONE_LAUNCH
        ok = ok && hipFuncSetAttribute((const void*)fwd_kernel<0, NPHASE>, hipFuncAttributeMaxDynamicSharedMemorySize, LDS_BYTES) == hipSuccess;
        int per_cu = 0; (void)hipOccupancyMaxActiveBlocksPerMultiprocessor(&per_cu, (const void*)fwd_kernel<0, NPHASE>, NTHR, LDS_BYTES); (void)hipGetLastError();
        if (per_cu < 1) fprintf(stderr, "kernel_launch: occupancy query says %d blocks/CU\n", per_cu);
#else
#define SETA(p) ok = ok && hipFuncSetAttribute((const void*)fwd_kernel<p, p + 1>, hipFuncAttributeMaxDynamicSharedMemorySize, LDS_BYTES) == hipSuccess;
        SETA(0) SETA(1) SETA(2) SETA(3) SETA(4) SETA(5) SETA(6) SETA(7) SETA(8) SETA(9)
#undef SETA
#endif
        if (!ok) { fprintf(stderr, "kernel_launch: hipFuncSetAttribute failed\n"); grid = -1; return; }
        grid = cus > 256 ? 256 : cus;
    }
    if (grid < 0) return;
    Args a{};
    for (int i = 0; i < 27; ++i) a.in[i] = (const float*)d_in[i];
    a.out = (float*)d_out; a.ws = (unsigned char*)d_ws;
#if ONE_LAUNCH
    a.ph_lo = 0; a.ph_hi = NPHASE;
#if !USE_CG
    if (hipMemsetAsync((char*)d_ws + WS_CTL, 0, CTL_ZERO_BYTES, stream) != hipSuccess) { fprintf(stderr, "kernel_launch: hipMemsetAsync failed\n"); return; }
#endif
    void* args[] = {&a};
    hipError_t e = hipLaunchCooperativeKernel((const void*)fwd_kernel<0, NPHASE>, dim3(grid), dim3(NTHR), args, LDS_BYTES, stream);
    if (e != hipSuccess) fprintf(stderr, "cooperative launch failed: %s (grid %d)\n", hipGetErrorString(e), grid);
#else
#define LAUNCH(p) hipLaunchKernelGGL((fwd_kernel<p, p + 1>), dim3(grid), dim3(NTHR), LDS_BYTES, stream, a);
    LAUNCH(0) LAUNCH(1) LAUNCH(2) LAUNCH(3) LAUNCH(4) LAUNCH(5) LAUNCH(6) LAUNCH(7) LAUNCH(8) LAUNCH(9)
#undef LAUNCH
#endif
}
```

Measured before the change: 2.957 ms.

## Prefetch next RWKV work item into registers, stage post inputs in LDS, use fast math

```diff
diff --git a/kernel.hip b/kernel.hip
--- a/kernel.hip
+++ b/kernel.hip
@@ -45,6 +45,15 @@
 #pragma unroll
     for (int o = 1; o < 64; o <<= 1) v += __shfl_xor(v, o);
     return v;
+}
+__device__ __forceinline__ float wave_sum_dpp(float v) {
+    int x = __float_as_int(v);
+    v += __int_as_float(__builtin_amdgcn_update_dpp(0, x, 0xB1, 0xF, 0xF, true)); x = __float_as_int(v);
+    v += __int_as_float(__builtin_amdgcn_update_dpp(0, x, 0x4E, 0xF, 0xF, true)); x = __float_as_int(v);
+    v += __int_as_float(__builtin_amdgcn_update_dpp(0, x, 0x124, 0xF, 0xF, true)); x = __float_as_int(v);
+    v += __int_as_float(__builtin_amdgcn_update_dpp(0, x, 0x128, 0xF, 0xF, true)); x = __float_as_int(v);
+    const float a = __int_as_float(__builtin_amdgcn_readlane(x, 0)), b = __int_as_float(__builtin_amdgcn_readlane(x, 16)), c = __int_as_float(__builtin_amdgcn_readlane(x, 32)), d = __int_as_float(__builtin_amdgcn_readlane(x, 48));
+    return (a + b) + (c + d);
 }
 #define LDS_WAIT() asm volatile("s_waitcnt lgkmcnt(0)" ::: "memory")
 #define VM_WAIT() asm volatile("s_waitcnt vmcnt(0)" ::: "memory")
@@ -305,6 +314,7 @@
 #pragma unroll
     for (int j = 0; j < 8; ++j) { glo[j] = gain[8 * qd + j]; ghi[j] = gain[32 + 8 * qd + j]; }
     const float osc = (g < 8) ? QSCALE : 1.0f;
+#pragma unroll 4
     for (int m = gw; m < MTOK; m += NGW) {
         const int pos = m < SP ? m : ((m - SP) & (SS - 1));
         bf16_t* p = Z + (size_t)m * ZP + g * 64 + 8 * qd;
@@ -316,7 +326,7 @@
 #pragma unroll
         for (int j = 0; j < 8; ++j) ss += lo[j] * lo[j] + hi[j] * hi[j];
         ss += __shfl_xor(ss, 1); ss += __shfl_xor(ss, 2);
-        const float rstd = 1.0f / sqrtf(ss * (1.f / 64.f) + NORM_EPS);
+        const float rstd = __builtin_amdgcn_rsqf(ss * (1.f / 64.f) + NORM_EPS);
         const f32x4* rp = (const f32x4*)(rope + ((size_t)pos * 32 + 8 * qd) * 2);
         float ol[8], oh[8];
 #pragma unroll
@@ -351,7 +361,7 @@
 }
 __device__ __forceinline__ void kload2(bf16x8* kf, lds_cptr kp, int j) { kf[2 * j] = *(const LAS bf16x8*)(kp + j * 2048); kf[2 * j + 1] = *(const LAS bf16x8*)(kp + j * 2048 + 512); }
 
-__device__ __forceinline__ void attn_unit(int row0, int S, int h, int qb, bf16_t* Z, LAS unsigned char* shm, float lam, const float* subln_g) {
+__device__ __forceinline__ void attn_unit(int row0, int S, int h, int qb, bf16_t* Z, LAS unsigned char* shm, float lam, const float* subln_g, bf16_t* Ob, int opitch) {
     int tid_ = threadIdx.x; asm volatile("" : "+v"(tid_));
     const int tid = tid_, lane = tid & 63, r32 = lane & 31, hi = lane >> 5; const int wid = __builtin_amdgcn_readfirstlane(tid >> 6);
     const unsigned lds0 = (unsigned)(uintptr_t)shm;
@@ -502,7 +512,7 @@
 #pragma unroll
                 for (int r = 0; r < 16; ++r) stash[crow(r, hi) * 128 + d0 * 32 + r32] = f2bf(o[d0][r]);
             LDS_WAIT(); asm volatile("" ::: "memory");
-            bf16_t* Ow = Z + qrow * ZP + ZQ + h * 128;
+            bf16_t* Ow = Ob + qrow * opitch + ZQ + h * 128;
 #pragma unroll
             for (int i = 0; i < 4; ++i) { const int row = i * 8 + (lane >> 3), ch = lane & 7;
                 const u32x4 w0 = *(const LAS u32x4*)(stash + row * 128 + ch * 16), w1 = *(const LAS u32x4*)(stash + row * 128 + ch * 16 + 8);
@@ -518,7 +528,7 @@
 #pragma unroll
                 for (int j = 0; j < 4; ++j) { x0[j] = cvt_pk_bf16(v[2 * j] * rs * subln_g[ch * 16 + 2 * j], v[2 * j + 1] * rs * subln_g[ch * 16 + 2 * j + 1]);
                                               x1[j] = cvt_pk_bf16(v[8 + 2 * j] * rs * subln_g[ch * 16 + 8 + 2 * j], v[9 + 2 * j] * rs * subln_g[ch * 16 + 9 + 2 * j]); }
-                *(u32x4*)(Ow + (size_t)row * ZP + ch * 16) = x0; *(u32x4*)(Ow + (size_t)row * ZP + ch * 16 + 8) = x1; }
+                *(u32x4*)(Ow + (size_t)row * opitch + ch * 16) = x0; *(u32x4*)(Ow + (size_t)row * opitch + ch * 16 + 8) = x1; }
             LDS_WAIT();
         }
         asm volatile("s_waitcnt vmcnt(0) lgkmcnt(0)\n\ts_barrier" ::: "memory");
@@ -537,7 +547,8 @@
 constexpr int O_TW = O_LAB, O_ADN = O_LAK, O_WL = O_ARB, O_AR = O_XT, PF = 272;
 static_assert(O_END <= LDS_BYTES && 64 * PF <= 2 * MAT, "rwkv lds");
 __device__ __forceinline__ int crow(int r, int hi) { return (r & 3) + 8 * (r >> 2) + 4 * hi; }
-__device__ __forceinline__ float sigmoidf_(float x) { return 1.0f / (1.0f + __expf(-x)); }
+__device__ __forceinline__ float sigmoidf_(float x) { return __builtin_amdgcn_rcpf(1.0f + __expf(-x)); }
+__device__ __forceinline__ float tanhf_(float x) { return 1.0f - 2.0f * __builtin_amdgcn_rcpf(__expf(2.0f * x) + 1.0f); }
 __device__ __forceinline__ void load10(const bf16_t* zc, int t_lo, int S, float (&z)[10]) {
 #pragma unroll
     for (int i = 0; i < 10; ++i) { const int t = t_lo - 1 + i; z[i] = (t >= 0 && t < S) ? bf2f(zc[(size_t)t * ZP]) : 0.f; }
@@ -557,7 +568,16 @@
 }
 __device__ __forceinline__ void st4(LAS unsigned char* p, float a, float b, float c, float d) { u32x2 w; w.x = cvt_pk_bf16(a, b); w.y = cvt_pk_bf16(c, d); *(LAS u32x2*)p = w; }
 
-__device__ __forceinline__ void s1_item(const Frame& F, const Args& a, int d, int q, int h, int ck, unsigned char* slot) {
+__device__ __forceinline__ void s1_stage_load(const Args& a, int tid, int q, int h, int ck, u32x4 (&v)[6]) {
+    const int row0 = seq_row0(q), S = seq_len(q), t0 = ck * 64;
+    const bf16_t* Zs = (const bf16_t*)(a.ws + WS_Z) + (size_t)row0 * ZP;
+#pragma unroll
+    for (int k = 0; k < 6; ++k) { const int c = tid + k * NTHR; const int seg = c >> 3, part = c & 7, row = seg / 5, grp = seg - row * 5, t = t0 - 1 + row;
+        const int colb = grp < 3 ? ZRR + grp * 512 + h * 64 : (grp == 3 ? ZWD : ZAD);
+        v[k] = (u32x4){0u, 0u, 0u, 0u};
+        if (c < 66 * 5 * 8 && t >= 0 && t < S) v[k] = *(const u32x4*)(Zs + (size_t)t * ZP + colb + part * 8); }
+}
+__device__ __forceinline__ void s1_item(const Frame& F, const Args& a, int d, int q, int h, int ck, unsigned char* slot, u32x4 (&stg)[6], bool has_next, int nq, int nh, int nck) {
     LAS unsigned char* L = F.lds;
     int lane_ = F.lane; asm volatile("" : "+v"(lane_));
     const int lane = lane_, w = F.wave, tid = w * 64 + lane, r32 = lane & 31, hi = lane >> 5;
@@ -569,14 +589,18 @@
 #define TAU(u) (d == 0 ? tau0 + (u) : tau0 + 7 - (u))
     const float* mup = inp(L, 11); const float* mun = inp(L, 12);
     const int ch = h * 64 + j;
+    bf16x8 wfr[4];
+    { const int which = w >> 2, mt = (w >> 1) & 1;
+      const bf16_t* WT = (const bf16_t*)(a.ws + WS_LORA) + (which ? 2 * 512 * 64 : 0) + ((size_t)d * 512 + h * 64 + 32 * mt + r32) * 64;
+#pragma unroll
+      for (int ks = 0; ks < 4; ++ks) wfr[ks] = *(const bf16x8*)(WT + 16 * ks + 8 * hi); }
     {
-#pragma unroll 1
-        for (int c = tid; c < 66 * 5 * 8; c += NTHR) { const int seg = c >> 3, part = c & 7, row = seg / 5, grp = seg - row * 5, t = t0 - 1 + row;
-            const int colb = grp < 3 ? ZRR + grp * 512 + h * 64 : (grp == 3 ? ZWD : ZAD);
-            u32x4 v = {0u, 0u, 0u, 0u}; if (t >= 0 && t < S) v = *(const u32x4*)(Zs + (size_t)t * ZP + colb + part * 8);
-            *(LAS u32x4*)(L + O_ZS + (grp * 66 + row) * P + part * 16) = v; }
-    }
-    __syncthreads();
+#pragma unroll
+        for (int k = 0; k < 6; ++k) { const int c = tid + k * NTHR; const int seg = c >> 3, part = c & 7, row = seg / 5, grp = seg - row * 5;
+            if (c < 66 * 5 * 8) *(LAS u32x4*)(L + O_ZS + (grp * 66 + row) * P + part * 16) = stg[k]; }
+    }
+    __syncthreads();
+    if (has_next) s1_stage_load(a, tid, nq, nh, nck, stg);
     const LAS unsigned char* zsb = L + O_ZS + (t_lo - t0) * P + j * 2;
 #define LD10(z, g) do { _Pragma("unroll") for (int i_ = 0; i_ < 10; ++i_) z[i_] = bf2f(*(const LAS bf16_t*)(zsb + ((g) * 66 + i_) * P)); } while (0)
     {
@@ -584,18 +608,17 @@
         const float mpw = mup[ZWD - ZRR + j], mnw = mun[ZWD - ZRR + j], mpa = mup[ZAD - ZRR + j], mna = mun[ZAD - ZRR + j];
 #pragma unroll
         for (int u = 0; u < 8; ++u) { const int tau = TAU(u);
-            *(LAS bf16_t*)(L + O_TW + tau * P + j * 2) = f2bf(tanhf(tshift(zw, u, mpw, mnw)));
+            *(LAS bf16_t*)(L + O_TW + tau * P + j * 2) = f2bf(tanhf_(tshift(zw, u, mpw, mnw)));
             *(LAS bf16_t*)(L + O_ADN + tau * P + j * 2) = f2bf(tshift(za, u, mpa, mna)); }
     }
     __syncthreads();
     {
         const int which = w >> 2, mt = (w >> 1) & 1, nt = w & 1;
-        const bf16_t* WT = (const bf16_t*)(a.ws + WS_LORA) + (which ? 2 * 512 * 64 : 0) + ((size_t)d * 512 + h * 64 + 32 * mt + r32) * 64;
         const LAS unsigned char* B = L + (which ? O_ADN : O_TW);
         f32x16 acc = f32x16{};
 #pragma unroll
-        for (int ks = 0; ks < 4; ++ks) { const bf16x8 av = *(const bf16x8*)(WT + 16 * ks + 8 * hi), bv = *(const LAS bf16x8*)(B + (32 * nt + r32) * P + (16 * ks + 8 * hi) * 2);
-            acc = __builtin_amdgcn_mfma_f32_32x32x16_bf16(av, bv, acc, 0, 0, 0); }
+        for (int ks = 0; ks < 4; ++ks) { const bf16x8 bv = *(const LAS bf16x8*)(B + (32 * nt + r32) * P + (16 * ks + 8 * hi) * 2);
+            acc = __builtin_amdgcn_mfma_f32_32x32x16_bf16(wfr[ks], bv, acc, 0, 0, 0); }
         const float* bias = (which ? inp(L, 15) : inp(L, 13)) + d * 512 + h * 64 + 32 * mt;
         LAS unsigned char* O = L + (which ? O_AR : O_WL) + (32 * nt + r32) * PF;
 #pragma unroll
@@ -614,9 +637,9 @@
             const float wl = *(const LAS float*)(L + O_WL + tau * PF + j * 4), ar = *(const LAS float*)(L + O_AR + tau * PF + j * 4);
             ld[u] = -0.6065306597126334f * sigmoidf_(wl); const float arate = sigmoidf_(ar);
             rr[u] = tshift(zr, u, mpr, mnr); const float k0 = tshift(zk, u, mpk, mnk); vv[u] = tshift(zv, u, mpv, mnv);
-            const float kkr = k0 * kkc; const float ssq = wave_sum(kkr * kkr); const float kkn = kkr * (1.0f / sqrtf(ssq + 1e-12f));
+            const float kkr = k0 * kkc; const float ssq = wave_sum_dpp(kkr * kkr); const float kkn = kkr * __builtin_amdgcn_rsqf(ssq + 1e-12f);
             kd[u] = k0 * (1.0f + (arate - 1.0f) * kac); aa[u] = -kkn; bb[u] = kkn * arate;
-            const float bsum = wave_sum(rr[u] * kd[u] * rkc);
+            const float bsum = wave_sum_dpp(rr[u] * kd[u] * rkc);
             if (lane == 0) bon[(size_t)(t_lo + u) * 8] = bsum; }
         float tot = 0.f;
 #pragma unroll
@@ -801,43 +824,72 @@
 #undef CKOF
 }
 
-__device__ __forceinline__ void post_item(const Frame& F, const Args& a, int q, int h, int blk) {
-    LAS unsigned char* L = F.lds; constexpr int PS = 272, O_SG = 0, O_G = 64 * PS;
-    const int lane = F.lane, w = F.wave, r32 = lane & 31, hi = lane >> 5, j = lane, tg = w;
-    const int row0 = seq_row0(q), S = seq_len(q), t_lo = blk * 64 + 8 * tg;
+constexpr int PO_V = 0, PO_G = PO_V + 66 * 144, PO_Y0 = PO_G + 66 * 272, PO_Y1 = PO_Y0 + 64 * 144, PO_SG = PO_Y1 + 64 * 144, PO_GF = PO_SG + 64 * 272, PO_END = PO_GF + 64 * 272;
+static_assert(PO_END <= PTRS_OFF, "post lds");
+__device__ __forceinline__ void post_decode(int c, int& reg, int& row, int& part) {
+    if (c < 528) { reg = 0; row = c >> 3; part = c & 7; } else if (c < 1584) { reg = 1; row = (c - 528) >> 4; part = (c - 528) & 15; }
+    else if (c < 2096) { reg = 2; row = (c - 1584) >> 3; part = (c - 1584) & 7; } else { reg = 3; row = (c - 2096) >> 3; part = (c - 2096) & 7; }
+}
+__device__ __forceinline__ void post_stage_load(const Args& a, int tid, int q, int h, int blk, u32x4 (&v)[6]) {
+    const int row0 = seq_row0(q), S = seq_len(q), t0 = blk * 64;
+    const bf16_t* Zs = (const bf16_t*)(a.ws + WS_Z) + (size_t)row0 * ZP;
+#pragma unroll
+    for (int k = 0; k < 6; ++k) { const int c = tid + k * NTHR; int reg, row, part; post_decode(c, reg, row, part);
+        const int t = reg < 2 ? t0 - 1 + row : t0 + row; const int col = reg == 0 ? ZRV + h * 64 : reg == 1 ? ZGD : reg == 2 ? ZRR + h * 64 : ZRK + h * 64;
+        v[k] = (u32x4){0u, 0u, 0u, 0u};
+        if (c < 2608 && t >= 0 && t < S) v[k] = *(const u32x4*)(Zs + (size_t)t * ZP + col + part * 8); }
+}
+__device__ __forceinline__ void post_item(const Frame& F, const Args& a, int q, int h, int blk, u32x4 (&stg)[6], bool has_next, int nq, int nh, int nblk) {
+    LAS unsigned char* L = F.lds;
+    int lane_ = F.lane; asm volatile("" : "+v"(lane_));
+    const int lane = lane_, w = F.wave, tid = w * 64 + lane, r32 = lane & 31, hi = lane >> 5, j = lane, tg = w;
+    const int row0 = seq_row0(q), t_lo = blk * 64 + 8 * tg;
     bf16_t* Zs = (bf16_t*)(a.ws + WS_Z) + (size_t)row0 * ZP;
     const float* mup = inp(L, 11); const float* mun = inp(L, 12);
+    bf16x8 gfr[8];
+    { const bf16_t* GT = (const bf16_t*)(a.ws + WS_LORA) + 4 * 512 * 64 + ((size_t)h * 64 + 32 * ((w >> 1) & 1) + r32) * 128;
+#pragma unroll
+      for (int ks = 0; ks < 8; ++ks) gfr[ks] = *(const bf16x8*)(GT + 16 * ks + 8 * hi); }
+#pragma unroll
+    for (int k = 0; k < 6; ++k) { const int c = tid + k * NTHR; int reg, row, part; post_decode(c, reg, row, part);
+        const int off = reg == 0 ? PO_V + row * 144 : reg == 1 ? PO_G + row * 272 : reg == 2 ? PO_Y0 + row * 144 : PO_Y1 + row * 144;
+        if (c < 2608) *(LAS u32x4*)(L + off + part * 16) = stg[k]; }
+    __syncthreads();
+    if (has_next) post_stage_load(a, tid, nq, nh, nblk, stg);
     {
-        float z0[10], z1[10]; load10(Zs + ZGD + j, t_lo, S, z0); load10(Zs + ZGD + 64 + j, t_lo, S, z1);
+        float z0[10], z1[10];
+#pragma unroll
+        for (int i = 0; i < 10; ++i) { z0[i] = bf2f(*(const LAS bf16_t*)(L + PO_G + (8 * tg + i) * 272 + j * 2)); z1[i] = bf2f(*(const LAS bf16_t*)(L + PO_G + (8 * tg + i) * 272 + (64 + j) * 2)); }
         const float mp0 = mup[ZGD - ZRR + j], mn0 = mun[ZGD - ZRR + j], mp1 = mup[ZGD - ZRR + 64 + j], mn1 = mun[ZGD - ZRR + 64 + j];
 #pragma unroll
-        for (int u = 0; u < 8; ++u) { *(LAS bf16_t*)(L + O_SG + (8 * tg + u) * PS + j * 2) = f2bf(sigmoidf_(tshift(z0, u, mp0, mn0)));
-                                      *(LAS bf16_t*)(L + O_SG + (8 * tg + u) * PS + (64 + j) * 2) = f2bf(sigmoidf_(tshift(z1, u, mp1, mn1))); }
+        for (int u = 0; u < 8; ++u) { *(LAS bf16_t*)(L + PO_SG + (8 * tg + u) * 272 + j * 2) = f2bf(sigmoidf_(tshift(z0, u, mp0, mn0)));
+                                      *(LAS bf16_t*)(L + PO_SG + (8 * tg + u) * 272 + (64 + j) * 2) = f2bf(sigmoidf_(tshift(z1, u, mp1, mn1))); }
     }
     __syncthreads();
     if (w < 4) {
         const int mt = w >> 1, nt = w & 1;
-        const bf16_t* GT = (const bf16_t*)(a.ws + WS_LORA) + 4 * 512 * 64 + ((size_t)h * 64 + 32 * mt + r32) * 128;
         f32x16 acc = f32x16{};
 #pragma unroll
-        for (int ks = 0; ks < 8; ++ks) { const bf16x8 av = *(const bf16x8*)(GT + 16 * ks + 8 * hi), bv = *(const LAS bf16x8*)(L + O_SG + (32 * nt + r32) * PS + (16 * ks + 8 * hi) * 2);
-            acc = __builtin_amdgcn_mfma_f32_32x32x16_bf16(av, bv, acc, 0, 0, 0); }
-#pragma unroll
-        for (int g = 0; g < 4; ++g) *(LAS f32x4*)(L + O_G + (32 * nt + r32) * PS + (32 * mt + 8 * g + 4 * hi) * 4) = (f32x4){acc[4 * g], acc[4 * g + 1], acc[4 * g + 2], acc[4 * g + 3]};
+        for (int ks = 0; ks < 8; ++ks) { const bf16x8 bv = *(const LAS bf16x8*)(L + PO_SG + (32 * nt + r32) * 272 + (16 * ks + 8 * hi) * 2);
+            acc = __builtin_amdgcn_mfma_f32_32x32x16_bf16(gfr[ks], bv, acc, 0, 0, 0); }
+#pragma unroll
+        for (int g = 0; g < 4; ++g) *(LAS f32x4*)(L + PO_GF + (32 * nt + r32) * 272 + (32 * mt + 8 * g + 4 * hi) * 4) = (f32x4){acc[4 * g], acc[4 * g + 1], acc[4 * g + 2], acc[4 * g + 3]};
     }
     __syncthreads();
     {
         const int ch = h * 64 + j;
-        float zv[10]; load10(Zs + ZRV + ch, t_lo, S, zv);
+        float zv[10];
+#pragma unroll
+        for (int i = 0; i < 10; ++i) zv[i] = bf2f(*(const LAS bf16_t*)(L + PO_V + (8 * tg + i) * 144 + j * 2));
         const float mpv = mup[1024 + ch], mnv = mun[1024 + ch], lg = inp(L, 21)[ch], lb = inp(L, 22)[ch];
         const float* bon0 = (const float*)(a.ws + WS_BONUS) + (size_t)row0 * 8 + h; const float* bon1 = bon0 + (size_t)MTOK * 8;
 #pragma unroll
         for (int u = 0; u < 8; ++u) { const int t = t_lo + u;
-            const float y = bf2f(Zs[(size_t)t * ZP + ZRR + ch]) + bf2f(Zs[(size_t)t * ZP + ZRK + ch]);
-            const float mean = wave_sum(y) * (1.f / 64.f); const float dv = y - mean; const float var = wave_sum(dv * dv) * (1.f / 64.f);
-            const float yn = dv * (1.0f / sqrtf(var + LNX_EPS)) * lg + lb;
+            const float y = bf2f(*(const LAS bf16_t*)(L + PO_Y0 + (8 * tg + u) * 144 + j * 2)) + bf2f(*(const LAS bf16_t*)(L + PO_Y1 + (8 * tg + u) * 144 + j * 2));
+            const float mean = wave_sum_dpp(y) * (1.f / 64.f); const float dv = y - mean; const float var = wave_sum_dpp(dv * dv) * (1.f / 64.f);
+            const float yn = dv * __builtin_amdgcn_rsqf(var + LNX_EPS) * lg + lb;
             const float bsum = bon0[(size_t)t * 8] + bon1[(size_t)t * 8];
-            const float g = *(const LAS float*)(L + O_G + (8 * tg + u) * PS + j * 4);
+            const float g = *(const LAS float*)(L + PO_GF + (8 * tg + u) * 272 + j * 4);
             Zs[(size_t)t * ZP + ZRR + ch] = f2bf((yn + bsum * tshift(zv, u, mpv, mnv)) * g); }
     }
     __syncthreads();
@@ -913,6 +965,9 @@
 #ifndef USE_CG
 #define USE_CG 0
 #endif
+#ifndef PROBE_DOUBLE
+#define PROBE_DOUBLE 0
+#endif
 constexpr int NPHASE = 10;
 constexpr int NOJUMP = 1 << 30;
 template <int LO, int HI>
@@ -944,15 +999,30 @@
 #define RSYNC() do { } while (0)
 #endif
 #define IN(k) (LO <= (k) && (k) < HI)
-    if constexpr (IN(0)) { p0_prologue(F, a); SEAM(0); }
+    if constexpr (IN(0)) { p0_prologue(F, a); SEAM(0);
+#if PROBE_DOUBLE == 4
+        p0_prologue(F, a); RSYNC();
+#endif
+    }
     if constexpr (IN(1)) { pg8::Gemm g{(const char*)a.out, (const bf16_t*)(ws + WS_WIN), MTOK, ZP, DM, DM * 2, NOJUMP, 0}; pg8::StaticOrder S; S.init(MTOK, ZP, F.G, (int)blockIdx.x);
-        pg8::EpiZ E{Z, ZP}; pg8::gemm_phase<pg8::EpiZ, pg8::StaticOrder, true>(F.lds, g, S, E); SEAM(1); }
+        pg8::EpiZ E{Z, ZP}; pg8::gemm_phase<pg8::EpiZ, pg8::StaticOrder, true>(F.lds, g, S, E); SEAM(1);
+#if PROBE_DOUBLE == 3
+        pg8::gemm_phase<pg8::EpiZ, pg8::StaticOrder, true>(F.lds, g, S, E); RSYNC();
+#endif
+    }
     if constexpr (IN(2)) { qk_prep(F, a);
 #pragma unroll 1
         for (int rnd = 0; rnd < 2; ++rnd) {
-            for (int it = F.vcu; it < 4096; it += F.G) {
-                int d, q, h, ck; if (rnd == 0) { ck = it & 255; h = (it >> 8) & 7; d = it >> 11; q = 0; } else { ck = it & 31; h = (it >> 5) & 7; q = 1 + ((it >> 8) & 7); d = it >> 11; }
-                rw::s1_item(F, a, d, q, h, ck, slots + (size_t)it * SLOT_BYTES); }
+            for (int rep = 0; rep < (PROBE_DOUBLE == 2 ? 2 : 1); ++rep) {
+#define S1_DECODE(it_, d_, q_, h_, ck_) do { if (rnd == 0) { ck_ = (it_) & 255; h_ = ((it_) >> 8) & 7; d_ = (it_) >> 11; q_ = 0; } else { ck_ = (it_) & 31; h_ = ((it_) >> 5) & 7; q_ = 1 + (((it_) >> 8) & 7); d_ = (it_) >> 11; } } while (0)
+                u32x4 stg[6];
+                { int d, q, h, ck; S1_DECODE(F.vcu, d, q, h, ck); if (F.vcu < 4096) rw::s1_stage_load(a, F.tid, q, h, ck, stg); }
+#pragma unroll 1
+                for (int it = F.vcu; it < 4096; it += F.G) {
+                    int d, q, h, ck, nd, nq, nh, nck; S1_DECODE(it, d, q, h, ck); const int nit = it + F.G; S1_DECODE(nit, nd, nq, nh, nck); (void)nd;
+                    rw::s1_item(F, a, d, q, h, ck, slots + (size_t)it * SLOT_BYTES, stg, nit < 4096, nq, nh, nck); }
+#undef S1_DECODE
+            }
             RSYNC();
             {
                 const int nchain = rnd == 0 ? 16 : 128;
@@ -962,13 +1032,26 @@
             if (rnd == 0) RSYNC();
         }
         SEAM(2); }
-    if constexpr (IN(3)) { for (int it = F.vcu; it < 4096; it += F.G) { if (it < 2048) rw::post_item(F, a, 0, it >> 8, it & 255); else { const int r = it - 2048; rw::post_item(F, a, 1 + (r >> 8), (r >> 5) & 7, r & 31); } }
+    if constexpr (IN(3)) {
+#define PO_DECODE(it_, q_, h_, b_) do { if ((it_) < 2048) { q_ = 0; h_ = (it_) >> 8; b_ = (it_) & 255; } else { const int r_ = (it_) - 2048; q_ = 1 + (r_ >> 8); h_ = (r_ >> 5) & 7; b_ = r_ & 31; } } while (0)
+        u32x4 stg[6];
+        { int q, h, b; PO_DECODE(F.vcu, q, h, b); if (F.vcu < 4096) rw::post_stage_load(a, F.tid, q, h, b, stg); }
+#pragma unroll 1
+        for (int it = F.vcu; it < 4096; it += F.G) { int q, h, b, nq, nh, nb; PO_DECODE(it, q, h, b); const int nit = it + F.G; PO_DECODE(nit, nq, nh, nb);
+            rw::post_item(F, a, q, h, b, stg, nit < 4096, nq, nh, nb); }
+#undef PO_DECODE
         SEAM(3); }
     if constexpr (IN(4)) {
         float lam; { const float p1 = wave_sum(a.in[6][F.lane] * a.in[7][F.lane]), p2 = wave_sum(a.in[8][F.lane] * a.in[9][F.lane]); lam = __expf(p1) - __expf(p2) + LAMBDA_INIT; }
+#if PROBE_DOUBLE == 1
         for (int v = F.vcu; v < 256; v += F.G) {
-            att::attn_unit(0, SP, v >> 6, v & 63, Z, F.lds, lam, a.in[10]);
-            att::attn_unit(SP + (v >> 5) * SS, SS, (v >> 3) & 3, v & 7, Z, F.lds, lam, a.in[10]); }
+            att::attn_unit(0, SP, v >> 6, v & 63, Z, F.lds, lam, a.in[10], (bf16_t*)a.out, 512);
+            att::attn_unit(SP + (v >> 5) * SS, SS, (v >> 3) & 3, v & 7, Z, F.lds, lam, a.in[10], (bf16_t*)a.out, 512); }
+        RSYNC();
+#endif
+        for (int v = F.vcu; v < 256; v += F.G) {
+            att::attn_unit(0, SP, v >> 6, v & 63, Z, F.lds, lam, a.in[10], Z, ZP);
+            att::attn_unit(SP + (v >> 5) * SS, SS, (v >> 3) & 3, v & 7, Z, F.lds, lam, a.in[10], Z, ZP); }
         SEAM(4); }
     if constexpr (IN(5)) { pg8::Gemm g{(const char*)Z, (const bf16_t*)(ws + WS_WOUT), MTOK, DM, DM, ZP * 2, 8, 2048}; pg8::StaticOrder S; S.init(MTOK, DM, F.G, (int)blockIdx.x);
         pg8::EpiOut E{a.in[0], a.in[1], a.out, Z, (float*)(ws + WS_ROWSQ)}; pg8::gemm_phase<pg8::EpiOut, pg8::StaticOrder, true>(F.lds, g, S, E); SEAM(5); }
```

New measurement: 2.638 ms. 1.12x faster.
